# Kernel tuning notes

Hardware: AMD Instinct MI355X
Metric: run time of the kernel (lower is better)

Reference implementation:

```python
"""One inference step (prompt group + sample group) of a 2-layer hybrid recurrent decoder trunk.

Each layer (post-norm, DeepNorm residual scaling):
  z = x @ w_in (one combined input projection, columns split among all branches and gates)
  A: RG-LRU branch  (width-4 causal depthwise conv -> RG-LRU recurrence) * gelu(gate branch)
  B: short gated conv branch  B * conv_w3(C * h)
  C: S5 diagonal complex SSM (groups of 16 channels -> 64-dim complex state per group),
     Re(C state) + D u, then gelu + GLU
  each branch projected to D_MODEL, merged by per-channel sigmoid gates from z, then w_out
  x = LN(alpha*x + mixer(x));  x = LN(alpha*x + sqrelu_mlp(x))

Inputs:
  x_prompt (BATCH, SEQ, D_MODEL), x_sample (DEC_BATCH, DEC_SEQ, D_MODEL)
  state_lru_conv (DEPTH, DEC_BATCH, 3, LRU_WIDTH)   last 3 pre-conv rows of the RG-LRU branch
  state_lru_h    (DEPTH, DEC_BATCH, LRU_WIDTH)      RG-LRU hidden state
  state_sconv    (DEPTH, DEC_BATCH, 2, SC_WIDTH)    last 2 rows of C*h (short-conv input)
  state_ssm_re   (DEPTH, DEC_BATCH, SSM_GROUPS, SSM_STATE)  S5 state, real part
  state_ssm_im   (DEPTH, DEC_BATCH, SSM_GROUPS, SSM_STATE)  S5 state, imaginary part
  then the per-layer weights (leading DEPTH axis).
Outputs (tuple):
  y_prompt (BATCH, SEQ, D_MODEL), y_sample (DEC_BATCH, DEC_SEQ, D_MODEL),
  new_lru_conv_p (DEPTH, BATCH, 3, LRU_WIDTH), new_lru_h_p (DEPTH, BATCH, LRU_WIDTH),
  new_sconv_p (DEPTH, BATCH, 2, SC_WIDTH), new_ssm_re_p / new_ssm_im_p (DEPTH, BATCH, SSM_GROUPS, SSM_STATE),
  new_lru_conv_s (DEPTH, DEC_BATCH, 3, LRU_WIDTH), new_lru_h_s (DEPTH, DEC_BATCH, LRU_WIDTH),
  new_sconv_s (DEPTH, DEC_BATCH, 2, SC_WIDTH), new_ssm_re_s / new_ssm_im_s (DEPTH, DEC_BATCH, SSM_GROUPS, SSM_STATE)
"""
import math
import jax, jax.numpy as jnp
from jax import lax

D_MODEL = 1024
BATCH = 8
SEQ = 2048
DEPTH = 2
DEC_BATCH = 128
DEC_SEQ = 4

LRU_WIDTH = D_MODEL // 2
LRU_HEADS = 8
LRU_HEAD_DIM = LRU_WIDTH // LRU_HEADS
LRU_CONV = 4
LRU_C = 8.0
SC_WIDTH = D_MODEL // 2
SC_CONV = 3
SSM_WIDTH = D_MODEL // 2
SSM_GROUP = 16
SSM_GROUPS = SSM_WIDTH // SSM_GROUP
SSM_STATE = 64
N_BRANCH = 3
D_FF = 4 * D_MODEL
N_IN = 2 * LRU_WIDTH + 3 * SC_WIDTH + SSM_WIDTH + N_BRANCH * D_MODEL
SPLITS = [LRU_WIDTH, 2 * LRU_WIDTH, 2 * LRU_WIDTH + SC_WIDTH, 2 * LRU_WIDTH + 2 * SC_WIDTH,
          2 * LRU_WIDTH + 3 * SC_WIDTH, 2 * LRU_WIDTH + 3 * SC_WIDTH + SSM_WIDTH]
ALPHA = (2 * DEPTH) ** 0.25
BETA = (8 * DEPTH) ** -0.25
LN_EPS = 1e-5


F32 = jnp.float32


def layer_norm(x, g, b):
    xf = x.astype(F32)
    mu = jnp.mean(xf, axis=-1, keepdims=True)
    var = jnp.mean(jnp.square(xf - mu), axis=-1, keepdims=True)
    y = (xf - mu) * lax.rsqrt(var + LN_EPS) * g.astype(F32) + b.astype(F32)
    return y.astype(x.dtype)


def causal_conv(u, buf, w):
    K = w.shape[0]
    L = u.shape[1]
    up = jnp.concatenate([buf.astype(u.dtype), u], axis=1)
    out = up[:, 0:L] * w[0]
    for k in range(1, K):
        out = out + up[:, k:k + L] * w[k]
    return out, up[:, -(K - 1):]


def real_linear_scan(a, b, h0):
    def comb(e1, e2):
        a1, b1 = e1
        a2, b2 = e2
        return a1 * a2, a2 * b1 + b2
    A, B = lax.associative_scan(comb, (a, b), axis=1)
    h = A * h0[:, None] + B
    return h, h[:, -1]


def complex_linear_scan(a_re, a_im, b_re, b_im, h0_re, h0_im):
    def comb(e1, e2):
        ar1, ai1, br1, bi1 = e1
        ar2, ai2, br2, bi2 = e2
        return (ar2 * ar1 - ai2 * ai1, ar2 * ai1 + ai2 * ar1,
                ar2 * br1 - ai2 * bi1 + br2, ar2 * bi1 + ai2 * br1 + bi2)
    Ar, Ai, Br, Bi = lax.associative_scan(comb, (a_re, a_im, b_re, b_im), axis=1)
    h0r = h0_re[:, None]
    h0i = h0_im[:, None]
    h_re = Ar * h0r - Ai * h0i + Br
    h_im = Ar * h0i + Ai * h0r + Bi
    return h_re, h_im


def mixer(x, lru_conv_buf, lru_h, sc_buf, ssm_re, ssm_im, p):
    bsz, L, _ = x.shape
    dt_ = x.dtype
    z = x @ p["w_in"]
    xa, ya, sb, sc, sh, us, gl = jnp.split(z, SPLITS, axis=-1)

    xa_c, new_lru_conv = causal_conv(xa, lru_conv_buf, p["conv_a_w"])
    xa_c = xa_c + p["conv_a_b"]
    xh = xa_c.reshape(bsz, L, LRU_HEADS, LRU_HEAD_DIM)
    gx = jax.nn.sigmoid(jnp.einsum('blhi,hij->blhj', xh, p["gate_x_w"]).reshape(bsz, L, LRU_WIDTH) + p["gate_x_b"])
    ga = jax.nn.sigmoid(jnp.einsum('blhi,hij->blhj', xh, p["gate_a_w"]).reshape(bsz, L, LRU_WIDTH) + p["gate_a_b"])
    log_a = -LRU_C * ga.astype(F32) * jax.nn.softplus(-p["lru_lambda"].astype(F32))
    a = jnp.exp(log_a)
    bx = jnp.sqrt(-jnp.expm1(2.0 * log_a)) * (gx * xa_c).astype(F32)
    h, h_last = real_linear_scan(a, bx, lru_h.astype(F32))
    out_a = (h.astype(dt_) * jax.nn.gelu(ya)) @ p["proj_a"]

    u = sc * sh
    cu, new_sc = causal_conv(u, sc_buf, p["conv_b_w"])
    out_b = (sb * cu) @ p["proj_b"]

    a_re = p["ssm_a_re"].astype(F32)
    a_im = p["ssm_a_im"].astype(F32)
    step = jnp.exp(p["ssm_log_dt"].astype(F32))
    mag = jnp.exp(step * a_re)
    abar_re = mag * jnp.cos(step * a_im)
    abar_im = mag * jnp.sin(step * a_im)
    den = a_re * a_re + a_im * a_im
    nr = abar_re - 1.0
    ni = abar_im
    coef_re = (nr * a_re + ni * a_im) / den
    coef_im = (ni * a_re - nr * a_im) / den
    b_re = p["ssm_b_re"].astype(F32)
    b_im = p["ssm_b_im"].astype(F32)
    bbar_re = coef_re[..., None] * b_re - coef_im[..., None] * b_im
    bbar_im = coef_re[..., None] * b_im + coef_im[..., None] * b_re
    uf = us.astype(F32)
    ug = uf.reshape(bsz, L, SSM_GROUPS, SSM_GROUP)
    bu_re = jnp.einsum('blgc,gpc->blgp', ug, bbar_re)
    bu_im = jnp.einsum('blgc,gpc->blgp', ug, bbar_im)
    h_re, h_im = complex_linear_scan(jnp.broadcast_to(abar_re, bu_re.shape),
                                     jnp.broadcast_to(abar_im, bu_im.shape),
                                     bu_re, bu_im, ssm_re.astype(F32), ssm_im.astype(F32))
    y = (jnp.einsum('blgp,gcp->blgc', h_re, p["ssm_c_re"].astype(F32))
         - jnp.einsum('blgp,gcp->blgc', h_im, p["ssm_c_im"].astype(F32)))
    y = y.reshape(bsz, L, SSM_WIDTH) + p["ssm_d"].astype(F32) * uf
    zc = jax.nn.gelu(y).astype(dt_)
    out_c = (zc * jax.nn.sigmoid(zc @ p["glu_w"] + p["glu_b"])) @ p["proj_c"]

    g = jax.nn.sigmoid(gl).reshape(bsz, L, N_BRANCH, D_MODEL)
    m = g[:, :, 0] * out_a + g[:, :, 1] * out_b + g[:, :, 2] * out_c
    out = m @ p["w_out"]
    new_states = (new_lru_conv.astype(lru_conv_buf.dtype), h_last.astype(lru_h.dtype),
                  new_sc.astype(sc_buf.dtype), h_re[:, -1].astype(ssm_re.dtype),
                  h_im[:, -1].astype(ssm_im.dtype))
    return out, new_states


def trunk_layer(x, lru_conv_buf, lru_h, sc_buf, ssm_re, ssm_im, p):
    m, st = mixer(x, lru_conv_buf, lru_h, sc_buf, ssm_re, ssm_im, p)
    x = layer_norm(ALPHA * x + m, p["ln1_g"], p["ln1_b"])
    f = jnp.square(jax.nn.relu(x @ p["mlp_up"])) @ p["mlp_down"]
    x = layer_norm(ALPHA * x + f, p["ln2_g"], p["ln2_b"])
    return x, st


def setup_inputs(seed: int = 0) -> dict:
    key = jax.random.key(seed)
    ks = jax.random.split(key, 40)
    nrm = lambda k, s, sc: jax.random.normal(k, s, F32) * sc
    rad = jax.random.uniform(ks[12], (DEPTH, LRU_WIDTH), F32, 0.9, 0.999)
    n_idx = jnp.arange(SSM_STATE, dtype=F32)
    lo, hi = math.log(0.001), math.log(0.1)
    return {
        "x_prompt": nrm(ks[0], (BATCH, SEQ, D_MODEL), 1.0),
        "x_sample": nrm(ks[1], (DEC_BATCH, DEC_SEQ, D_MODEL), 1.0),
        "state_lru_conv": nrm(ks[2], (DEPTH, DEC_BATCH, LRU_CONV - 1, LRU_WIDTH), 1.0),
        "state_lru_h": nrm(ks[3], (DEPTH, DEC_BATCH, LRU_WIDTH), 0.5),
        "state_sconv": nrm(ks[4], (DEPTH, DEC_BATCH, SC_CONV - 1, SC_WIDTH), 0.5),
        "state_ssm_re": nrm(ks[5], (DEPTH, DEC_BATCH, SSM_GROUPS, SSM_STATE), 0.3),
        "state_ssm_im": nrm(ks[6], (DEPTH, DEC_BATCH, SSM_GROUPS, SSM_STATE), 0.3),
        "w_in": nrm(ks[7], (DEPTH, D_MODEL, N_IN), D_MODEL ** -0.5),
        "conv_a_w": nrm(ks[8], (DEPTH, LRU_CONV, LRU_WIDTH), LRU_CONV ** -0.5),
        "conv_a_b": nrm(ks[9], (DEPTH, LRU_WIDTH), 0.01),
        "gate_x_w": nrm(ks[10], (DEPTH, LRU_HEADS, LRU_HEAD_DIM, LRU_HEAD_DIM), LRU_HEAD_DIM ** -0.5),
        "gate_x_b": nrm(ks[11], (DEPTH, LRU_WIDTH), 0.01),
        "gate_a_w": nrm(ks[13], (DEPTH, LRU_HEADS, LRU_HEAD_DIM, LRU_HEAD_DIM), LRU_HEAD_DIM ** -0.5),
        "gate_a_b": nrm(ks[14], (DEPTH, LRU_WIDTH), 0.01),
        "lru_lambda": jnp.log(rad) - jnp.log1p(-rad),
        "conv_b_w": nrm(ks[15], (DEPTH, SC_CONV, SC_WIDTH), SC_CONV ** -0.5),
        "ssm_a_re": -0.5 + nrm(ks[16], (DEPTH, SSM_GROUPS, SSM_STATE), 0.01),
        "ssm_a_im": math.pi * n_idx + nrm(ks[17], (DEPTH, SSM_GROUPS, SSM_STATE), 0.01),
        "ssm_log_dt": lo + (hi - lo) * jax.random.uniform(ks[18], (DEPTH, SSM_GROUPS, SSM_STATE), F32),
        "ssm_b_re": nrm(ks[19], (DEPTH, SSM_GROUPS, SSM_STATE, SSM_GROUP), (2 * SSM_GROUP) ** -0.5),
        "ssm_b_im": nrm(ks[20], (DEPTH, SSM_GROUPS, SSM_STATE, SSM_GROUP), (2 * SSM_GROUP) ** -0.5),
        "ssm_c_re": nrm(ks[21], (DEPTH, SSM_GROUPS, SSM_GROUP, SSM_STATE), (2 * SSM_STATE) ** -0.5),
        "ssm_c_im": nrm(ks[22], (DEPTH, SSM_GROUPS, SSM_GROUP, SSM_STATE), (2 * SSM_STATE) ** -0.5),
        "ssm_d": nrm(ks[23], (DEPTH, SSM_WIDTH), 1.0),
        "glu_w": nrm(ks[24], (DEPTH, SSM_WIDTH, SSM_WIDTH), SSM_WIDTH ** -0.5),
        "glu_b": nrm(ks[25], (DEPTH, SSM_WIDTH), 0.01),
        "proj_a": nrm(ks[26], (DEPTH, LRU_WIDTH, D_MODEL), LRU_WIDTH ** -0.5),
        "proj_b": nrm(ks[27], (DEPTH, SC_WIDTH, D_MODEL), SC_WIDTH ** -0.5),
        "proj_c": nrm(ks[28], (DEPTH, SSM_WIDTH, D_MODEL), SSM_WIDTH ** -0.5),
        "w_out": nrm(ks[29], (DEPTH, D_MODEL, D_MODEL), BETA * D_MODEL ** -0.5),
        "ln1_g": 1.0 + nrm(ks[30], (DEPTH, D_MODEL), 0.01),
        "ln1_b": nrm(ks[31], (DEPTH, D_MODEL), 0.01),
        "mlp_up": nrm(ks[32], (DEPTH, D_MODEL, D_FF), D_MODEL ** -0.5),
        "mlp_down": nrm(ks[33], (DEPTH, D_FF, D_MODEL), BETA * D_FF ** -0.5),
        "ln2_g": 1.0 + nrm(ks[34], (DEPTH, D_MODEL), 0.01),
        "ln2_b": nrm(ks[35], (DEPTH, D_MODEL), 0.01),
    }


def reference(x_prompt, x_sample, state_lru_conv, state_lru_h, state_sconv, state_ssm_re, state_ssm_im,
              w_in, conv_a_w, conv_a_b, gate_x_w, gate_x_b, gate_a_w, gate_a_b, lru_lambda, conv_b_w,
              ssm_a_re, ssm_a_im, ssm_log_dt, ssm_b_re, ssm_b_im, ssm_c_re, ssm_c_im, ssm_d, glu_w, glu_b,
              proj_a, proj_b, proj_c, w_out, ln1_g, ln1_b, mlp_up, mlp_down, ln2_g, ln2_b):
    dt_ = x_prompt.dtype
    z_lru_conv = jnp.zeros((BATCH, LRU_CONV - 1, LRU_WIDTH), dt_)
    z_lru_h = jnp.zeros((BATCH, LRU_WIDTH), dt_)
    z_sconv = jnp.zeros((BATCH, SC_CONV - 1, SC_WIDTH), dt_)
    z_ssm = jnp.zeros((BATCH, SSM_GROUPS, SSM_STATE), dt_)

    yp, ys = x_prompt, x_sample
    sp = [[] for _ in range(5)]
    ss = [[] for _ in range(5)]
    for i in range(DEPTH):
        p = {
            "w_in": w_in[i], "conv_a_w": conv_a_w[i], "conv_a_b": conv_a_b[i],
            "gate_x_w": gate_x_w[i], "gate_x_b": gate_x_b[i], "gate_a_w": gate_a_w[i],
            "gate_a_b": gate_a_b[i], "lru_lambda": lru_lambda[i], "conv_b_w": conv_b_w[i],
            "ssm_a_re": ssm_a_re[i], "ssm_a_im": ssm_a_im[i], "ssm_log_dt": ssm_log_dt[i],
            "ssm_b_re": ssm_b_re[i], "ssm_b_im": ssm_b_im[i], "ssm_c_re": ssm_c_re[i],
            "ssm_c_im": ssm_c_im[i], "ssm_d": ssm_d[i], "glu_w": glu_w[i], "glu_b": glu_b[i],
            "proj_a": proj_a[i], "proj_b": proj_b[i], "proj_c": proj_c[i], "w_out": w_out[i],
            "ln1_g": ln1_g[i], "ln1_b": ln1_b[i], "mlp_up": mlp_up[i], "mlp_down": mlp_down[i],
            "ln2_g": ln2_g[i], "ln2_b": ln2_b[i],
        }
        yp, stp = trunk_layer(yp, z_lru_conv, z_lru_h, z_sconv, z_ssm, z_ssm, p)
        ys, sts = trunk_layer(ys, state_lru_conv[i], state_lru_h[i], state_sconv[i],
                              state_ssm_re[i], state_ssm_im[i], p)
        for j in range(5):
            sp[j].append(stp[j])
            ss[j].append(sts[j])
    new_lru_conv_p = jnp.stack(sp[0], 0)
    new_lru_h_p = jnp.stack(sp[1], 0)
    new_sconv_p = jnp.stack(sp[2], 0)
    new_ssm_re_p = jnp.stack(sp[3], 0)
    new_ssm_im_p = jnp.stack(sp[4], 0)
    new_lru_conv_s = jnp.stack(ss[0], 0)
    new_lru_h_s = jnp.stack(ss[1], 0)
    new_sconv_s = jnp.stack(ss[2], 0)
    new_ssm_re_s = jnp.stack(ss[3], 0)
    new_ssm_im_s = jnp.stack(ss[4], 0)
    return (yp, ys, new_lru_conv_p, new_lru_h_p, new_sconv_p, new_ssm_re_p, new_ssm_im_p,
            new_lru_conv_s, new_lru_h_s, new_sconv_s, new_ssm_re_s, new_ssm_im_s)
```

## Files before the change

### kernel.hip

```cpp
#include <hip/hip_runtime.h>
#include <hip/hip_cooperative_groups.h>
#include <cstdio>
namespace cg = cooperative_groups;
#define REP_GEMM 1
#define REP_ELEM 1
#define REP_SYNC 1
#define GSYNC() do { for (int _s = 0; _s < REP_SYNC; ++_s) { bar_n += (unsigned)G; gbar(bar_ctr, bar_n); } } while (0)

#define LAS __attribute__((address_space(3)))
typedef unsigned short bf16_t;
typedef short bf16x8 __attribute__((ext_vector_type(8)));
typedef float f32x4 __attribute__((ext_vector_type(4)));
typedef float f32x2 __attribute__((ext_vector_type(2)));
typedef unsigned u32x4 __attribute__((ext_vector_type(4)));
typedef unsigned u32x2 __attribute__((ext_vector_type(2)));

constexpr int MP = 16384, MS = 512, M = MP + MS, D = 1024, NIN = 6144, BW = 512, DFF = 4096;
constexpr int NTHR = 512;
constexpr float ALPHA = 1.41421356237f;
constexpr float LN_EPS = 1e-5f;

constexpr size_t S17 = (size_t)M * 512 * 2;
constexpr size_t OFF_WUP = 0;
constexpr size_t OFF_WDOWN = OFF_WUP + (size_t)4096 * 1024 * 2;
constexpr size_t OFF_R = OFF_WDOWN + (size_t)4096 * 1024 * 2;
constexpr size_t OFF_XB = OFF_R + 4 * S17;
constexpr size_t OFF_BIG = OFF_XB + 2 * S17;
constexpr size_t OFF_H = OFF_BIG;
constexpr size_t OFF_WIN = OFF_BIG;
constexpr size_t OFF_WP = OFF_WIN + (size_t)6144 * 1024 * 2;
constexpr size_t OFF_WGLU = OFF_WP + (size_t)3 * 1024 * 512 * 2;
constexpr size_t OFF_WOUT = OFF_WGLU + (size_t)512 * 512 * 2;
constexpr size_t OFF_WGATE = OFF_WOUT + (size_t)1024 * 1024 * 2;
constexpr size_t OFF_W1T = OFF_WGATE + (size_t)1024 * 512 * 2;
constexpr size_t OFF_WYT = OFF_W1T + (size_t)32 * 128 * 256 * 2;
constexpr size_t OFF_GL8 = OFF_WYT + (size_t)32 * 256 * 384 * 2;
constexpr size_t OFF_YA = OFF_GL8 + (size_t)M * 3072;
constexpr size_t OFF_APACK = OFF_YA + S17;
constexpr size_t OFF_S = OFF_APACK + (size_t)32 * 1024 * 384 * 2;
constexpr size_t OFF_MB = OFF_APACK;
constexpr size_t OFF_USS = OFF_S + (size_t)32 * 1024 * 128 * 4;
constexpr size_t OFF_CAR = OFF_USS + (size_t)512 * 512 * 2;
constexpr size_t OFF_BAR = OFF_CAR + (size_t)8 * 32 * 512 * 8;
constexpr size_t OFF_PD = OFF_BAR + 256;
constexpr size_t OFF_PW = OFF_GL8;
constexpr size_t PART_STRIDE = (size_t)MS * 1024;
constexpr size_t WS_END = OFF_PD + 3 * PART_STRIDE * 4;
static_assert(OFF_PD >= OFF_H + (size_t)M * 4096 * 2, "down partials must not overlap h");
static_assert(WS_END <= (size_t)268435456, "workspace map exceeds 256 MiB");
static_assert(OFF_MB + (size_t)M * 1024 * 2 <= OFF_USS, "m overlay");
static_assert(OFF_H + (size_t)M * 4096 * 2 <= (size_t)268435456, "h overlay");

constexpr size_t O_Y = 0;
constexpr size_t O_LCP = (size_t)M * 1024;
constexpr size_t O_LHP = O_LCP + 2 * 8 * 3 * 512;
constexpr size_t O_SCP = O_LHP + 2 * 8 * 512;
constexpr size_t O_SRP = O_SCP + 2 * 8 * 2 * 512;
constexpr size_t O_SIP = O_SRP + 2 * 8 * 2048;
constexpr size_t O_LCS = O_SIP + 2 * 8 * 2048;
constexpr size_t O_LHS = O_LCS + 2 * 128 * 3 * 512;
constexpr size_t O_SCS = O_LHS + 2 * 128 * 512;
constexpr size_t O_SRS = O_SCS + 2 * 128 * 2 * 512;
constexpr size_t O_SIS = O_SRS + 2 * 128 * 2048;

struct Args { const float* in[36]; float* out; unsigned char* ws; };
typedef const __attribute__((address_space(4))) Args* AP;
__device__ __forceinline__ AP ld_args() {
#if defined(__HIP_DEVICE_COMPILE__)
    auto p = __builtin_amdgcn_kernarg_segment_ptr();
    asm volatile("" : "+s"(p));
    return (AP)p;
#else
    return nullptr;
#endif
}
enum { I_XP = 0, I_XS, I_SLC, I_SLH, I_SSC, I_SSR, I_SSI, I_WIN, I_CAW, I_CAB, I_GXW, I_GXB, I_GAW, I_GAB, I_LAM, I_CBW, I_SAR, I_SAI, I_SDT,
       I_SBR, I_SBI, I_SCR, I_SCI, I_SD, I_GLW, I_GLB, I_PA, I_PB, I_PC, I_WO, I_L1G, I_L1B, I_UP, I_DN, I_L2G, I_L2B };

__device__ __forceinline__ unsigned cvt_pk_bf16(float lo, float hi) { unsigned r; asm volatile("v_cvt_pk_bf16_f32 %0, %1, %2" : "=v"(r) : "v"(lo), "v"(hi)); return r; }
__device__ __forceinline__ bf16_t f2bf(float f) { return (bf16_t)(cvt_pk_bf16(f, 0.f) & 0xffffu); }
__device__ __forceinline__ float bf2f(unsigned short b) { return __uint_as_float(((unsigned)b) << 16); }
__device__ __forceinline__ float bflo(unsigned w) { return __uint_as_float(w << 16); }
__device__ __forceinline__ float bfhi(unsigned w) { return __uint_as_float(w & 0xffff0000u); }
__device__ __forceinline__ float sigm(float x) { return 1.0f / (1.0f + __expf(-x)); }
__device__ __forceinline__ float gelu_t(float x) { const float u = 0.7978845608f * (x + 0.044715f * x * x * x); return x / (1.0f + __expf(-2.0f * u)); }
__device__ __forceinline__ u32x4 pack8(const f32x4 a, const f32x4 b) { u32x4 w; w.x = cvt_pk_bf16(a[0], a[1]); w.y = cvt_pk_bf16(a[2], a[3]); w.z = cvt_pk_bf16(b[0], b[1]); w.w = cvt_pk_bf16(b[2], b[3]); return w; }
__device__ __forceinline__ void unpack8(const u32x4 w, float (&f)[8]) { f[0] = bflo(w.x); f[1] = bfhi(w.x); f[2] = bflo(w.y); f[3] = bfhi(w.y); f[4] = bflo(w.z); f[5] = bfhi(w.z); f[6] = bflo(w.w); f[7] = bfhi(w.w); }

__device__ __forceinline__ int otid() { int t = threadIdx.x; asm volatile("" : "+v"(t)); return t; }

__device__ __forceinline__ void gbar(unsigned* ctr, unsigned target) {
    asm volatile("s_waitcnt vmcnt(0)" ::: "memory");
    __syncthreads();
    if (threadIdx.x == 0) {
        __builtin_amdgcn_fence(__ATOMIC_RELEASE, "agent");
        asm volatile("s_waitcnt vmcnt(0)" ::: "memory");
        __hip_atomic_fetch_add(ctr, 1u, __ATOMIC_RELAXED, __HIP_MEMORY_SCOPE_AGENT);
        while (__hip_atomic_load(ctr, __ATOMIC_RELAXED, __HIP_MEMORY_SCOPE_AGENT) < target) __builtin_amdgcn_s_sleep(1);
        __builtin_amdgcn_fence(__ATOMIC_ACQUIRE, "agent");
        asm volatile("s_waitcnt vmcnt(0)" ::: "memory");
    }
    __syncthreads();
}

constexpr int BM = 256, BK = 64, HALF = 128, HTB = HALF * BK * 2, STAGE_BYTES = 8 * HTB;
__device__ __forceinline__ int lds_byte(int r, int c) { const int st = (r >> 4) * 2 + (c >> 5), rr = r & 15, cc = c & 31, ob = rr * 64 + cc * 2; return st * 1024 + (ob ^ (((ob >> 9) & 1) << 5)); }
__device__ __forceinline__ void stage_rc(int b, int& R, int& C) { const int st = b / 1024, sb = b % 1024, swz = sb ^ (((sb >> 9) & 1) << 5); R = (st >> 1) * 16 + swz / 64; C = (st & 1) * 32 + (swz % 64) / 2; }
__device__ __forceinline__ int perm32(int rho) { const int n = rho >> 4, i = rho & 15; return 8 * (i >> 2) + 4 * n + (i & 3); }
struct Unit { int pm, pn, z; };
__device__ __forceinline__ void tile_map(int L, int nM, int nN, int& pm, int& pn) {
    const int nwg = nM * nN; int wgid = L;
    { const int q = nwg / 8, r = nwg % 8, xcd = wgid % 8, off = wgid / 8; wgid = (xcd < r ? xcd * (q + 1) : r * (q + 1) + (xcd - r) * q) + off; }
    const int nig = 8 * nN, gid = wgid / nig, fm = gid * 8, gsz = (nM - fm) < 8 ? (nM - fm) : 8;
    pm = fm + ((wgid % nig) % gsz); pn = (wgid % nig) / gsz;
}

template <class P>
__device__ __forceinline__ void gemm_phase(LAS unsigned char* lds, const P& p) {
    const int tid = otid(), wid = __builtin_amdgcn_readfirstlane(tid >> 6), lane = tid & 63, wr = wid >> 2, wc = wid & 3, fr = lane & 15, fq = lane >> 4;
    unsigned voffA[2], voffB[2];
#pragma unroll
    for (int i = 0; i < 2; ++i) { int R, C; stage_rc(tid * 16 + i * 8192, R, C); const int Rb = P::PERM ? ((R & ~31) + perm32(R & 31)) : R;
        voffA[i] = (unsigned)(R * p.lda + C) * 2u; voffB[i] = (unsigned)(Rb * p.ldb + C) * 2u; }
    const size_t kstep = (size_t)(BK * 2);
    const size_t hA = (size_t)HALF * p.lda * 2, hB = (size_t)HALF * p.ldb * 2;
    const unsigned ldsw = (unsigned)wid * 1024u;
    const int aoff = lds_byte(wr * 64 + fr, fq * 8), boff = lds_byte(wc * 32 + fr, fq * 8);
#define PG8_SA(b, h) (((b) * 2 + (h)) * HTB)
#define PG8_SB(b, h) ((4 + (b) * 2 + (h)) * HTB)
#define PG8_STAGE(bufoff, gbase, voff) do { _Pragma("unroll") for (int _i = 0; _i < 2; ++_i) \
        __builtin_amdgcn_global_load_lds((const unsigned*)((const char*)(gbase) + (voff)[_i]), (LAS unsigned*)(lds + (bufoff) + ldsw + _i * 8192), 16, 0, 0); } while (0)
#define PG8_LDA(dst, b, h) do { _Pragma("unroll") for (int m = 0; m < 4; ++m) _Pragma("unroll") for (int k = 0; k < 2; ++k) dst[m][k] = *(const LAS bf16x8*)(lds + PG8_SA(b, h) + aoff + m * 2048 + k * 1024); } while (0)
#define PG8_LDB(dst, b, h) do { _Pragma("unroll") for (int n = 0; n < 2; ++n) _Pragma("unroll") for (int k = 0; k < 2; ++k) dst[n][k] = *(const LAS bf16x8*)(lds + PG8_SB(b, h) + boff + n * 2048 + k * 1024); } while (0)
#define PG8_MMA(ai, bj, At, Bt) do { __builtin_amdgcn_s_setprio(1); _Pragma("unroll") for (int m = 0; m < 4; ++m) _Pragma("unroll") for (int n = 0; n < 2; ++n) _Pragma("unroll") for (int k = 0; k < 2; ++k) \
        acc[ai][bj][m][n] = __builtin_amdgcn_mfma_f32_16x16x32_bf16(Bt[n][k], At[m][k], acc[ai][bj][m][n], 0, 0, 0); __builtin_amdgcn_s_setprio(0); } while (0)
#define PG8_WAIT_V(n) asm volatile("s_waitcnt vmcnt(" #n ")" ::: "memory")
#define PG8_WAIT_L(n) asm volatile("s_waitcnt lgkmcnt(" #n ")" ::: "memory")
#define PG8_BAR __builtin_amdgcn_s_barrier()
#define PG8_SCHED __builtin_amdgcn_sched_barrier(0)
    Unit cur, nxt; int ui = 0;
    if (!p.next(0, cur)) return;
    f32x4 acc[2][2][4][2];
#pragma unroll
    for (int a = 0; a < 2; ++a)
#pragma unroll
        for (int b = 0; b < 2; ++b)
#pragma unroll
            for (int m = 0; m < 4; ++m)
#pragma unroll
                for (int n = 0; n < 2; ++n) acc[a][b][m][n] = (f32x4){0.f, 0.f, 0.f, 0.f};
    bf16x8 At[4][2], B0[2][2], B1[2][2];
    const char* cA = p.aptr(cur); const char* cB = p.bptr(cur);
    PG8_STAGE(PG8_SB(0, 0), cB, voffB); PG8_STAGE(PG8_SA(0, 0), cA, voffA); PG8_STAGE(PG8_SB(0, 1), cB + hB, voffB); PG8_STAGE(PG8_SA(0, 1), cA + hA, voffA);
    if (wr == 1) PG8_BAR;
    PG8_WAIT_V(4); PG8_BAR;
    PG8_STAGE(PG8_SB(1, 0), cB + kstep, voffB); PG8_STAGE(PG8_SA(1, 0), cA + kstep, voffA); PG8_STAGE(PG8_SB(1, 1), cB + hB + kstep, voffB);
    PG8_WAIT_V(6); PG8_BAR;
    for (;;) {
        const bool has_next = p.next(ui + 1, nxt);
        const int nt = p.nt(cur);
        const char* nA = has_next ? p.aptr(nxt) : cA; const char* nB = has_next ? p.bptr(nxt) : cB;
        for (int t = 0; t < nt; t += 2) {
            const bool last = (t == nt - 2);
            const char* a1 = cA + (size_t)(t + 1) * kstep;
            const char* a2 = last ? nA : cA + (size_t)(t + 2) * kstep; const char* b2 = last ? nB : cB + (size_t)(t + 2) * kstep;
            const char* a3 = a2 + kstep; const char* b3 = b2 + kstep;
            PG8_LDB(B0, 0, 0); PG8_SCHED; PG8_LDA(At, 0, 0); PG8_STAGE(PG8_SA(1, 1), a1 + hA, voffA);
            PG8_WAIT_L(8); PG8_BAR; PG8_WAIT_L(0); PG8_MMA(0, 0, At, B0); PG8_BAR; PG8_SCHED;
            PG8_LDB(B1, 0, 1); PG8_STAGE(PG8_SB(0, 0), b2, voffB);
            PG8_BAR; PG8_WAIT_L(0); PG8_MMA(0, 1, At, B1); PG8_BAR;
            PG8_LDA(At, 0, 1); PG8_STAGE(PG8_SA(0, 0), a2, voffA);
            PG8_BAR; PG8_WAIT_L(0); PG8_MMA(1, 0, At, B0); PG8_BAR; PG8_SCHED;
            PG8_STAGE(PG8_SB(0, 1), b2 + hB, voffB);
            PG8_WAIT_V(6); PG8_BAR; PG8_MMA(1, 1, At, B1); PG8_BAR;
            PG8_LDB(B0, 1, 0); PG8_SCHED; PG8_LDA(At, 1, 0); PG8_STAGE(PG8_SA(0, 1), a2 + hA, voffA);
            PG8_WAIT_L(8); PG8_BAR; PG8_WAIT_L(0); PG8_MMA(0, 0, At, B0); PG8_BAR; PG8_SCHED;
            PG8_LDB(B1, 1, 1); PG8_STAGE(PG8_SB(1, 0), b3, voffB);
            PG8_BAR; PG8_WAIT_L(0); PG8_MMA(0, 1, At, B1); PG8_BAR;
            PG8_LDA(At, 1, 1); PG8_STAGE(PG8_SA(1, 0), a3, voffA);
            PG8_BAR; PG8_WAIT_L(0); PG8_MMA(1, 0, At, B0); PG8_BAR; PG8_SCHED;
            PG8_STAGE(PG8_SB(1, 1), b3 + hB, voffB);
            PG8_WAIT_V(6); PG8_BAR; PG8_MMA(1, 1, At, B1); PG8_BAR;
        }
        const bool rst = p.epi(acc, cur, wr, wc, fr, fq);
        if (!has_next) break;
        if (rst) {
#pragma unroll
            for (int a = 0; a < 2; ++a)
#pragma unroll
                for (int b = 0; b < 2; ++b)
#pragma unroll
                    for (int m = 0; m < 4; ++m)
#pragma unroll
                        for (int n = 0; n < 2; ++n) acc[a][b][m][n] = (f32x4){0.f, 0.f, 0.f, 0.f};
        }
        cur = nxt; cA = nA; cB = nB; ++ui;
    }
    PG8_WAIT_V(0);
    if (wr == 0) PG8_BAR;
    PG8_BAR;
#undef PG8_SA
#undef PG8_SB
#undef PG8_STAGE
#undef PG8_LDA
#undef PG8_LDB
#undef PG8_MMA
#undef PG8_WAIT_V
#undef PG8_WAIT_L
#undef PG8_BAR
#undef PG8_SCHED
}
typedef f32x4 Acc[2][2][4][2];

struct PG1 {
    __device__ __forceinline__ int nt(const Unit&) const { return K / BK; }
    static constexpr bool PERM = true;
    int K, lda, ldb, G, c;
    const bf16_t* A; const bf16_t* Bt;
    bf16_t *xa, *ya, *sb, *sc, *sh, *apack, *uss; unsigned char* gl8;
    __device__ __forceinline__ bool next(int i, Unit& u) const { const long L = (long)i * G + c; if (L >= 66 * 24) return false; tile_map((int)L, 66, 24, u.pm, u.pn); u.z = 0; return true; }
    __device__ __forceinline__ const char* aptr(const Unit& u) const { return (const char*)A + (size_t)u.pm * 256 * 1024 * 2; }
    __device__ __forceinline__ const char* bptr(const Unit& u) const { return (const char*)Bt + (size_t)u.pn * 256 * 1024 * 2; }
    __device__ __forceinline__ bool epi(Acc& acc, const Unit& u, int wr, int wc, int fr, int fq) const {
        const int pn = u.pn;
        if (pn < 10) {
            const int b = pn >> 1; bf16_t* base = b == 0 ? xa : b == 1 ? ya : b == 2 ? sb : b == 3 ? sc : sh;
#pragma unroll
            for (int ai = 0; ai < 2; ++ai)
#pragma unroll
                for (int m = 0; m < 4; ++m) { const size_t r = (size_t)u.pm * 256 + ai * 128 + wr * 64 + m * 16 + fr;
#pragma unroll
                    for (int bj = 0; bj < 2; ++bj) { const int col = (pn & 1) * 256 + bj * 128 + wc * 32 + 8 * fq;
                        *(u32x4*)(base + r * 512 + col) = pack8(acc[ai][bj][m][0], acc[ai][bj][m][1]); } }
        } else if (pn < 12) {
#pragma unroll
            for (int ai = 0; ai < 2; ++ai)
#pragma unroll
                for (int m = 0; m < 4; ++m) { const int r = u.pm * 256 + ai * 128 + wr * 64 + m * 16 + fr;
#pragma unroll
                    for (int bj = 0; bj < 2; ++bj) { const int cc = (pn - 10) * 256 + bj * 128 + wc * 32 + 8 * fq;
                        bf16_t* dst = (u.pm < 64) ? apack + ((size_t)((cc >> 4) * 1024 + (r >> 4)) * 384 + 128 + (r & 15) * 16 + (cc & 15)) : uss + (size_t)(r - MP) * 512 + cc;
                        *(u32x4*)dst = pack8(acc[ai][bj][m][0], acc[ai][bj][m][1]); } }
        } else {
#pragma unroll
            for (int ai = 0; ai < 2; ++ai)
#pragma unroll
                for (int m = 0; m < 4; ++m) { const size_t r = (size_t)u.pm * 256 + ai * 128 + wr * 64 + m * 16 + fr;
#pragma unroll
                    for (int bj = 0; bj < 2; ++bj) { const int col = (pn - 12) * 256 + bj * 128 + wc * 32 + 8 * fq;
                        unsigned q[8];
#pragma unroll
                        for (int n = 0; n < 2; ++n)
#pragma unroll
                            for (int j = 0; j < 4; ++j) { int v = (int)(sigm(acc[ai][bj][m][n][j]) * 256.0f); v = v < 0 ? 0 : (v > 255 ? 255 : v); q[n * 4 + j] = (unsigned)v; }
                        u32x2 w; w.x = q[0] | (q[1] << 8) | (q[2] << 16) | (q[3] << 24); w.y = q[4] | (q[5] << 8) | (q[6] << 16) | (q[7] << 24);
                        *(u32x2*)(gl8 + r * 3072 + col) = w; } }
        }
        return true;
    }
};

struct PGate {
    __device__ __forceinline__ int nt(const Unit&) const { return K / BK; }
    static constexpr bool PERM = false;
    int K, lda, ldb, G, c;
    const bf16_t* A; const bf16_t* Bt;
    const float *gxb, *gab, *lam; float* aout; bf16_t* bxout;
    __device__ __forceinline__ bool next(int i, Unit& u) const { const long L = (long)i * G + c; if (L >= 66 * 4) return false; tile_map((int)L, 66, 4, u.pm, u.pn); u.z = 0; return true; }
    __device__ __forceinline__ const char* aptr(const Unit& u) const { return (const char*)A + (size_t)u.pm * 256 * 512 * 2; }
    __device__ __forceinline__ const char* bptr(const Unit& u) const { return (const char*)Bt + (size_t)u.pn * 256 * 512 * 2; }
    __device__ __forceinline__ bool epi(Acc& acc, const Unit& u, int wr, int wc, int fr, int fq) const {
#pragma unroll
        for (int n = 0; n < 2; ++n) {
            const int ch0 = u.pn * 128 + wc * 32 + n * 16 + 4 * fq;
            const f32x4 bx4 = *(const f32x4*)(gxb + ch0), ba4 = *(const f32x4*)(gab + ch0), lm4 = *(const f32x4*)(lam + ch0);
            f32x4 kk;
#pragma unroll
            for (int j = 0; j < 4; ++j) kk[j] = -8.0f * log1pf(expf(-lm4[j]));
#pragma unroll
            for (int ai = 0; ai < 2; ++ai)
#pragma unroll
                for (int m = 0; m < 4; ++m) { const size_t r = (size_t)u.pm * 256 + ai * 128 + wr * 64 + m * 16 + fr;
                    const u32x2 xw = *(const u32x2*)(A + r * 512 + ch0);
                    const float xc[4] = {bflo(xw.x), bfhi(xw.x), bflo(xw.y), bfhi(xw.y)};
                    f32x4 av; float bv[4];
#pragma unroll
                    for (int j = 0; j < 4; ++j) { const float gx = sigm(acc[ai][0][m][n][j] + bx4[j]), ga = sigm(acc[ai][1][m][n][j] + ba4[j]);
                        const float la = kk[j] * ga; av[j] = __expf(la); bv[j] = __builtin_amdgcn_sqrtf(fmaxf(1.0f - av[j] * av[j], 0.f)) * gx * xc[j]; }
                    *(f32x4*)(aout + r * 512 + ch0) = av;
                    u32x2 w; w.x = cvt_pk_bf16(bv[0], bv[1]); w.y = cvt_pk_bf16(bv[2], bv[3]);
                    *(u32x2*)(bxout + r * 512 + ch0) = w; }
        }
        return true;
    }
};

struct PY {
    __device__ __forceinline__ int nt(const Unit&) const { return K / BK; }
    static constexpr bool PERM = true;
    int K, lda, ldb, G, c;
    const bf16_t* apack; const bf16_t* wyt; const float* dvec; bf16_t* zc;
    __device__ __forceinline__ bool next(int i, Unit& u) const { const long L = (long)i * G + c; if (L >= 128) return false; u.pm = (int)L; u.pn = (int)L >> 2; u.z = 0; return true; }
    __device__ __forceinline__ const char* aptr(const Unit& u) const { return (const char*)apack + (size_t)u.pm * 256 * 384 * 2; }
    __device__ __forceinline__ const char* bptr(const Unit& u) const { return (const char*)wyt + (size_t)u.pn * 256 * 384 * 2; }
    __device__ __forceinline__ bool epi(Acc& acc, const Unit& u, int wr, int wc, int fr, int fq) const {
        const int g = u.pn;
#pragma unroll
        for (int bj = 0; bj < 2; ++bj) {
            const int n0 = bj * 128 + wc * 32 + 8 * fq, ti = n0 >> 4, c0 = n0 & 15;
            const f32x4 d0 = *(const f32x4*)(dvec + g * 16 + c0), d1 = *(const f32x4*)(dvec + g * 16 + c0 + 4);
#pragma unroll
            for (int ai = 0; ai < 2; ++ai)
#pragma unroll
                for (int m = 0; m < 4; ++m) { const int rr = (u.pm & 3) * 256 + ai * 128 + wr * 64 + m * 16 + fr;
                    const u32x4 uw = *(const u32x4*)(apack + ((size_t)(g * 1024 + rr) * 384 + 128 + n0));
                    float uf[8]; unpack8(uw, uf);
                    f32x4 y0, y1;
#pragma unroll
                    for (int j = 0; j < 4; ++j) { y0[j] = gelu_t(acc[ai][bj][m][0][j] + d0[j] * uf[j]); y1[j] = gelu_t(acc[ai][bj][m][1][j] + d1[j] * uf[4 + j]); }
                    const size_t tok = (size_t)(rr >> 7) * 2048 + (rr & 127) * 16 + ti;
                    *(u32x4*)(zc + tok * 512 + g * 16 + c0) = pack8(y0, y1); }
        }
        return true;
    }
};

struct PGlu {
    __device__ __forceinline__ int nt(const Unit&) const { return K / BK; }
    static constexpr bool PERM = true;
    int K, lda, ldb, G, c;
    const bf16_t* A; const bf16_t* Bt; const float* bias; bf16_t* out;
    __device__ __forceinline__ bool next(int i, Unit& u) const { const long L = (long)i * G + c; if (L >= 66 * 2) return false; tile_map((int)L, 66, 2, u.pm, u.pn); u.z = 0; return true; }
    __device__ __forceinline__ const char* aptr(const Unit& u) const { return (const char*)A + (size_t)u.pm * 256 * 512 * 2; }
    __device__ __forceinline__ const char* bptr(const Unit& u) const { return (const char*)Bt + (size_t)u.pn * 256 * 512 * 2; }
    __device__ __forceinline__ bool epi(Acc& acc, const Unit& u, int wr, int wc, int fr, int fq) const {
#pragma unroll
        for (int bj = 0; bj < 2; ++bj) {
            const int col = u.pn * 256 + bj * 128 + wc * 32 + 8 * fq;
            const f32x4 b0 = *(const f32x4*)(bias + col), b1 = *(const f32x4*)(bias + col + 4);
#pragma unroll
            for (int ai = 0; ai < 2; ++ai)
#pragma unroll
                for (int m = 0; m < 4; ++m) { const size_t r = (size_t)u.pm * 256 + ai * 128 + wr * 64 + m * 16 + fr;
                    const u32x4 zw = *(const u32x4*)(A + r * 512 + col); float zf[8]; unpack8(zw, zf);
                    f32x4 y0, y1;
#pragma unroll
                    for (int j = 0; j < 4; ++j) { y0[j] = zf[j] * sigm(acc[ai][bj][m][0][j] + b0[j]); y1[j] = zf[4 + j] * sigm(acc[ai][bj][m][1][j] + b1[j]); }
                    *(u32x4*)(out + r * 512 + col) = pack8(y0, y1); }
        }
        return true;
    }
};

struct PMerge {
    __device__ __forceinline__ int nt(const Unit&) const { return K / BK; }
    static constexpr bool PERM = true;
    int K, lda, ldb, G, c;
    const bf16_t* a0; const bf16_t* wp; const unsigned char* gl8; bf16_t* mb;
    __device__ __forceinline__ bool next(int i, Unit& u) const { const int ti = i / 3; const long L = (long)ti * G + c; if (L >= 66 * 4) return false; tile_map((int)L, 66, 4, u.pm, u.pn); u.z = i - ti * 3; return true; }
    __device__ __forceinline__ const char* aptr(const Unit& u) const { const size_t off = (u.z == 2) ? (OFF_XB + S17 - OFF_R) : (size_t)u.z * S17; return (const char*)a0 + off + (size_t)u.pm * 256 * 512 * 2; }
    __device__ __forceinline__ const char* bptr(const Unit& u) const { return (const char*)wp + ((size_t)u.z * 1024 + (size_t)u.pn * 256) * 512 * 2; }
    __device__ __forceinline__ bool epi(Acc& acc, const Unit& u, int wr, int wc, int fr, int fq) const {
        const int br = u.z;
#pragma unroll
        for (int ai = 0; ai < 2; ++ai)
#pragma unroll
            for (int m = 0; m < 4; ++m) { const size_t r = (size_t)u.pm * 256 + ai * 128 + wr * 64 + m * 16 + fr;
#pragma unroll
                for (int bj = 0; bj < 2; ++bj) { const int col = u.pn * 256 + bj * 128 + wc * 32 + 8 * fq;
                    const u32x2 qc = *(const u32x2*)(gl8 + r * 3072 + br * 1024 + col);
                    if (br < 2) {
                        const u32x2 qn = *(const u32x2*)(gl8 + r * 3072 + (br + 1) * 1024 + col);
#pragma unroll
                        for (int j = 0; j < 4; ++j) {
                            const float gc0 = (float)((qc.x >> (8 * j)) & 255u) + 0.5f, gn0 = (float)((qn.x >> (8 * j)) & 255u) + 0.5f;
                            const float gc1 = (float)((qc.y >> (8 * j)) & 255u) + 0.5f, gn1 = (float)((qn.y >> (8 * j)) & 255u) + 0.5f;
                            acc[ai][bj][m][0][j] *= gc0 / gn0; acc[ai][bj][m][1][j] *= gc1 / gn1; }
                    } else {
                        f32x4 y0, y1;
#pragma unroll
                        for (int j = 0; j < 4; ++j) {
                            y0[j] = acc[ai][bj][m][0][j] * (((float)((qc.x >> (8 * j)) & 255u) + 0.5f) * (1.0f / 256.0f));
                            y1[j] = acc[ai][bj][m][1][j] * (((float)((qc.y >> (8 * j)) & 255u) + 0.5f) * (1.0f / 256.0f)); }
                        *(u32x4*)(mb + r * 1024 + col) = pack8(y0, y1);
                    } } }
        return br == 2;
    }
};

struct PWout {
    static constexpr bool PERM = false;
    int K, lda, ldb, G, c;
    const bf16_t* A; const bf16_t* Bt; const float* xp; const float* xs; float* R; float* part;
    __device__ __forceinline__ int nt(const Unit& u) const { return u.z < 0 ? 16 : 4; }
    __device__ __forceinline__ bool next(int i, Unit& u) const {
        const int nP = c < 256 ? (256 - c + G - 1) / G : 0;
        if (i < nP) { tile_map(i * G + c, 64, 4, u.pm, u.pn); u.z = -1; return true; }
        const int j = (i - nP) * G + c; if (j >= 32) return false;
        u.pm = 64 + (j >> 4); u.pn = (j >> 2) & 3; u.z = j & 3; return true; }
    __device__ __forceinline__ const char* aptr(const Unit& u) const { return (const char*)A + (size_t)u.pm * 256 * 1024 * 2 + (u.z < 0 ? 0 : u.z * 512); }
    __device__ __forceinline__ const char* bptr(const Unit& u) const { return (const char*)Bt + (size_t)u.pn * 256 * 1024 * 2 + (u.z < 0 ? 0 : u.z * 512); }
    __device__ __forceinline__ bool epi(Acc& acc, const Unit& u, int wr, int wc, int fr, int fq) const {
        const float* xsrc = (u.pm < 64) ? xp + (size_t)u.pm * 256 * 1024 : xs + (size_t)(u.pm - 64) * 256 * 1024;
#pragma unroll
        for (int ai = 0; ai < 2; ++ai)
#pragma unroll
            for (int m = 0; m < 4; ++m) { const int rl = ai * 128 + wr * 64 + m * 16 + fr; const size_t r = (size_t)u.pm * 256 + rl;
#pragma unroll
                for (int bj = 0; bj < 2; ++bj)
#pragma unroll
                    for (int n = 0; n < 2; ++n) { const int col = u.pn * 256 + bj * 128 + wc * 32 + n * 16 + 4 * fq;
                        float* pp = R + r * 1024 + col;
                        if (u.z <= 0) { const f32x4 xv = *(const f32x4*)(xsrc + (size_t)rl * 1024 + col); *(f32x4*)pp = xv * ALPHA + acc[ai][bj][m][n]; }
                        else *(f32x4*)(part + (size_t)(u.z - 1) * PART_STRIDE + (r - MP) * 1024 + col) = acc[ai][bj][m][n]; } }
        return true;
    }
};

struct PUp {
    __device__ __forceinline__ int nt(const Unit&) const { return K / BK; }
    static constexpr bool PERM = true;
    int K, lda, ldb, G, c;
    const bf16_t* A; const bf16_t* Bt; bf16_t* h;
    __device__ __forceinline__ bool next(int i, Unit& u) const { const long L = (long)i * G + c; if (L >= 66 * 16) return false; tile_map((int)L, 66, 16, u.pm, u.pn); u.z = 0; return true; }
    __device__ __forceinline__ const char* aptr(const Unit& u) const { return (const char*)A + (size_t)u.pm * 256 * 1024 * 2; }
    __device__ __forceinline__ const char* bptr(const Unit& u) const { return (const char*)Bt + (size_t)u.pn * 256 * 1024 * 2; }
    __device__ __forceinline__ bool epi(Acc& acc, const Unit& u, int wr, int wc, int fr, int fq) const {
#pragma unroll
        for (int ai = 0; ai < 2; ++ai)
#pragma unroll
            for (int m = 0; m < 4; ++m) { const size_t r = (size_t)u.pm * 256 + ai * 128 + wr * 64 + m * 16 + fr;
#pragma unroll
                for (int bj = 0; bj < 2; ++bj) { const int col = u.pn * 256 + bj * 128 + wc * 32 + 8 * fq;
                    f32x4 y0, y1;
#pragma unroll
                    for (int j = 0; j < 4; ++j) { const float v0 = fmaxf(acc[ai][bj][m][0][j], 0.f), v1 = fmaxf(acc[ai][bj][m][1][j], 0.f); y0[j] = v0 * v0; y1[j] = v1 * v1; }
                    *(u32x4*)(h + r * 4096 + col) = pack8(y0, y1); } }
        return true;
    }
};

struct PDown {
    static constexpr bool PERM = false;
    int K, lda, ldb, G, c;
    const bf16_t* A; const bf16_t* Bt; float* R; float* part;
    __device__ __forceinline__ int nt(const Unit& u) const { return u.z < 0 ? 64 : 16; }
    __device__ __forceinline__ bool next(int i, Unit& u) const {
        const int nP = c < 256 ? (256 - c + G - 1) / G : 0;
        if (i < nP) { tile_map(i * G + c, 64, 4, u.pm, u.pn); u.z = -1; return true; }
        const int j = (i - nP) * G + c; if (j >= 32) return false;
        u.pm = 64 + (j >> 4); u.pn = (j >> 2) & 3; u.z = j & 3; return true; }
    __device__ __forceinline__ const char* aptr(const Unit& u) const { return (const char*)A + (size_t)u.pm * 256 * 4096 * 2 + (u.z < 0 ? 0 : u.z * 2048); }
    __device__ __forceinline__ const char* bptr(const Unit& u) const { return (const char*)Bt + (size_t)u.pn * 256 * 4096 * 2 + (u.z < 0 ? 0 : u.z * 2048); }
    __device__ __forceinline__ bool epi(Acc& acc, const Unit& u, int wr, int wc, int fr, int fq) const {
#pragma unroll
        for (int ai = 0; ai < 2; ++ai)
#pragma unroll
            for (int m = 0; m < 4; ++m) { const size_t r = (size_t)u.pm * 256 + ai * 128 + wr * 64 + m * 16 + fr;
#pragma unroll
                for (int bj = 0; bj < 2; ++bj)
#pragma unroll
                    for (int n = 0; n < 2; ++n) { const int col = u.pn * 256 + bj * 128 + wc * 32 + n * 16 + 4 * fq;
                        float* pp = R + r * 1024 + col;
                        if (u.z <= 0) { const f32x4 xv = *(const f32x4*)pp; *(f32x4*)pp = xv + acc[ai][bj][m][n]; }
                        else *(f32x4*)(part + (size_t)(u.z - 1) * PART_STRIDE + (r - MP) * 1024 + col) = acc[ai][bj][m][n]; } }
        return true;
    }
};

__device__ __forceinline__ void tconv_tile4(const float* W, bf16_t* Wt, int K, int N, int tk, int tn4, float* sm) {
    const int tid = otid(), r = tid >> 3, c8 = (tid & 7) * 8;
    const float* src = W + (size_t)(tk * 64 + r) * N + tn4 * 256 + c8;
    f32x4 v[4][2];
#pragma unroll
    for (int q = 0; q < 4; ++q) { v[q][0] = *(const f32x4*)(src + q * 64); v[q][1] = *(const f32x4*)(src + q * 64 + 4); }
#pragma unroll
    for (int q = 0; q < 4; ++q)
#pragma unroll
        for (int j = 0; j < 4; ++j) { sm[q * 4160 + r * 65 + c8 + j] = v[q][0][j]; sm[q * 4160 + r * 65 + c8 + 4 + j] = v[q][1][j]; }
    __syncthreads();
    const int n = tid >> 3, k8 = (tid & 7) * 8;
#pragma unroll
    for (int q = 0; q < 4; ++q) { const float* t = sm + q * 4160;
        u32x4 w;
        w.x = cvt_pk_bf16(t[(k8 + 0) * 65 + n], t[(k8 + 1) * 65 + n]); w.y = cvt_pk_bf16(t[(k8 + 2) * 65 + n], t[(k8 + 3) * 65 + n]);
        w.z = cvt_pk_bf16(t[(k8 + 4) * 65 + n], t[(k8 + 5) * 65 + n]); w.w = cvt_pk_bf16(t[(k8 + 6) * 65 + n], t[(k8 + 7) * 65 + n]);
        *(u32x4*)(Wt + (size_t)(tn4 * 256 + q * 64 + n) * K + tk * 64 + k8) = w; }
    __syncthreads();
}

__device__ __forceinline__ void abar_pow(const float* are, const float* aim, const float* ldt, int sp, float e, float& pr, float& pi) {
    const float step = expf(ldt[sp]); const float x = e * step * are[sp], th = e * step * aim[sp];
    float s, c; sincosf(th, &s, &c); const float mg = expf(x); pr = mg * c; pi = mg * s;
}
__device__ __forceinline__ void ssm_coef(const float* are, const float* aim, const float* ldt, int sp, float& cr, float& ci) {
    const float step = expf(ldt[sp]); const float ar = are[sp], ai = aim[sp];
    const float x = step * ar, th = step * ai;
    float s, c; sincosf(th, &s, &c); const float em1 = expm1f(x); const float sh = sinf(0.5f * th);
    const float nr = em1 * c - 2.0f * sh * sh, ni = (em1 + 1.0f) * s;
    const float den = ar * ar + ai * ai;
    cr = (nr * ar + ni * ai) / den; ci = (ni * ar - nr * ai) / den;
}

__device__ __forceinline__ void prep_layer(AP a, int layer, float* sm) {
    unsigned char* ws = a->ws;
    const int G = gridDim.x;
    for (int t = blockIdx.x; t < 1072; t += G) {
        const float* W; bf16_t* Wt; int K, N, tt;
        if (t < 384) { tt = t; W = a->in[I_WIN] + (size_t)layer * 1024 * 6144; Wt = (bf16_t*)(ws + OFF_WIN); K = 1024; N = 6144; }
        else if (t < 480) { const int j = (t - 384) / 32; tt = (t - 384) % 32; W = a->in[I_PA + j] + (size_t)layer * 512 * 1024; Wt = (bf16_t*)(ws + OFF_WP) + (size_t)j * 1024 * 512; K = 512; N = 1024; }
        else if (t < 496) { tt = t - 480; W = a->in[I_GLW] + (size_t)layer * 512 * 512; Wt = (bf16_t*)(ws + OFF_WGLU); K = 512; N = 512; }
        else if (t < 560) { tt = t - 496; W = a->in[I_WO] + (size_t)layer * 1024 * 1024; Wt = (bf16_t*)(ws + OFF_WOUT); K = 1024; N = 1024; }
        else if (t < 816) { tt = t - 560; W = a->in[I_UP] + (size_t)layer * 1024 * 4096; Wt = (bf16_t*)(ws + OFF_WUP); K = 1024; N = 4096; }
        else { tt = t - 816; W = a->in[I_DN] + (size_t)layer * 4096 * 1024; Wt = (bf16_t*)(ws + OFF_WDOWN); K = 4096; N = 1024; }
        const int ntn = N / 256; tconv_tile4(W, Wt, K, N, tt / ntn, tt % ntn, sm);
    }
    const int gt = blockIdx.x * NTHR + otid(), GT = G * NTHR;
    {
        bf16_t* wg = (bf16_t*)(ws + OFF_WGATE);
        for (int idx = gt; idx < 1024 * 64; idx += GT) {
            const int n = idx >> 6, k0 = (idx & 63) * 8; const int pn = n >> 8, bj = (n >> 7) & 1, ch = pn * 128 + (n & 127), hd = ch >> 6, j = ch & 63;
            u32x4 w = (u32x4){0u, 0u, 0u, 0u};
            if ((k0 >> 6) == hd) { const float* src = a->in[bj ? I_GAW : I_GXW] + (size_t)layer * 8 * 64 * 64 + (size_t)hd * 4096 + (size_t)(k0 & 63) * 64 + j;
                w.x = cvt_pk_bf16(src[0], src[64]); w.y = cvt_pk_bf16(src[128], src[192]); w.z = cvt_pk_bf16(src[256], src[320]); w.w = cvt_pk_bf16(src[384], src[448]); }
            *(u32x4*)(wg + (size_t)n * 512 + k0) = w;
        }
    }
    const float* are = a->in[I_SAR] + layer * 2048; const float* aim = a->in[I_SAI] + layer * 2048; const float* ldt = a->in[I_SDT] + layer * 2048;
    const float* bre = a->in[I_SBR] + layer * 32768; const float* bim = a->in[I_SBI] + layer * 32768;
    const float* cre = a->in[I_SCR] + layer * 32768; const float* cim = a->in[I_SCI] + layer * 32768;
    {
        bf16_t* w1 = (bf16_t*)(ws + OFF_W1T);
        for (int idx = gt; idx < 32 * 128 * 32; idx += GT) {
            const int g = idx >> 12, n = (idx >> 5) & 127, k0 = (idx & 31) * 8, j = k0 >> 4, c0 = k0 & 15, p = n & 63, part = n >> 6, sp = g * 64 + p;
            float pr, pi, cr, ci; abar_pow(are, aim, ldt, sp, (float)(15 - j), pr, pi); ssm_coef(are, aim, ldt, sp, cr, ci);
            const float qr = pr * cr - pi * ci, qi = pr * ci + pi * cr;
            float o[8];
#pragma unroll
            for (int q = 0; q < 8; ++q) { const float br = bre[sp * 16 + c0 + q], bi = bim[sp * 16 + c0 + q]; o[q] = part ? (qr * bi + qi * br) : (qr * br - qi * bi); }
            u32x4 w; w.x = cvt_pk_bf16(o[0], o[1]); w.y = cvt_pk_bf16(o[2], o[3]); w.z = cvt_pk_bf16(o[4], o[5]); w.w = cvt_pk_bf16(o[6], o[7]);
            *(u32x4*)(w1 + ((size_t)(g * 128 + n) * 256 + k0)) = w;
        }
    }
    {
        bf16_t* wy = (bf16_t*)(ws + OFF_WYT);
        for (int idx = gt; idx < 32 * 256 * 16; idx += GT) {
            const int g = idx >> 12, n = (idx >> 4) & 255, k0 = (idx & 15) * 8, i = n >> 4, c = n & 15, part = k0 >> 6, p0 = k0 & 63;
            float o[8];
#pragma unroll
            for (int q = 0; q < 8; ++q) { const int p = p0 + q, sp = g * 64 + p; float pr, pi; abar_pow(are, aim, ldt, sp, (float)(i + 1), pr, pi);
                const float xr = cre[(g * 16 + c) * 64 + p], xi = cim[(g * 16 + c) * 64 + p];
                o[q] = part ? -(xr * pi + xi * pr) : (xr * pr - xi * pi); }
            u32x4 w; w.x = cvt_pk_bf16(o[0], o[1]); w.y = cvt_pk_bf16(o[2], o[3]); w.z = cvt_pk_bf16(o[4], o[5]); w.w = cvt_pk_bf16(o[6], o[7]);
            *(u32x4*)(wy + ((size_t)(g * 256 + n) * 384 + k0)) = w;
        }
        for (int idx = gt; idx < 32 * 256 * 4; idx += GT) {
            const int pq = idx & 3, c2 = (idx >> 2) & 15, c = (idx >> 6) & 15, g = idx >> 10;
            float km[16];
#pragma unroll
            for (int d = 0; d < 16; ++d) km[d] = 0.f;
            for (int pp = 0; pp < 16; ++pp) { const int p = pq * 16 + pp, sp = g * 64 + p; float ar, ai, cr, ci; abar_pow(are, aim, ldt, sp, 1.0f, ar, ai); ssm_coef(are, aim, ldt, sp, cr, ci);
                const float br = bre[sp * 16 + c2], bi = bim[sp * 16 + c2];
                const float bbr = cr * br - ci * bi, bbi = cr * bi + ci * br;
                const float xr = cre[(g * 16 + c) * 64 + p], xi = cim[(g * 16 + c) * 64 + p];
                float tr = xr * bbr - xi * bbi, ti = xr * bbi + xi * bbr;
#pragma unroll
                for (int d = 0; d < 16; ++d) { km[d] += tr; const float nr = tr * ar - ti * ai, ni = tr * ai + ti * ar; tr = nr; ti = ni; } }
#pragma unroll
            for (int d = 0; d < 16; ++d) { km[d] += __shfl_xor(km[d], 1); km[d] += __shfl_xor(km[d], 2); }
#pragma unroll
            for (int d = 0; d < 16; ++d) if ((d & 3) == pq) { const bf16_t kb = f2bf(km[d]);
                for (int i = d; i < 16; ++i) wy[(size_t)(g * 256 + i * 16 + c) * 384 + 128 + (i - d) * 16 + c2] = kb;
                if (d > 0) for (int i = 0; i < 16 - d; ++i) wy[(size_t)(g * 256 + i * 16 + c) * 384 + 128 + (i + d) * 16 + c2] = (bf16_t)0; }
        }
    }
}

__device__ __forceinline__ void prep_x(AP a) {
    bf16_t* xb = (bf16_t*)(a->ws + OFF_XB);
    const int gt = blockIdx.x * NTHR + otid(), GT = gridDim.x * NTHR;
    for (int idx = gt; idx < M * 128; idx += GT) {
        const size_t e = (size_t)idx * 8; const float* src = e < (size_t)MP * 1024 ? a->in[I_XP] + e : a->in[I_XS] + (e - (size_t)MP * 1024);
        const f32x4 v0 = *(const f32x4*)src, v1 = *(const f32x4*)(src + 4);
        *(u32x4*)(xb + e) = pack8(v0, v1);
    }
}

__device__ __forceinline__ void conv_phase(AP a, int layer) {
    unsigned char* ws = a->ws;
    const bf16_t* xa = (const bf16_t*)(ws + OFF_R); bf16_t* sb = (bf16_t*)(ws + OFF_R + S17);
    const bf16_t* sc = (const bf16_t*)(ws + OFF_R + 2 * S17); const bf16_t* sh = (const bf16_t*)(ws + OFF_R + 3 * S17);
    bf16_t* xac = (bf16_t*)(ws + OFF_XB);
    const float* caw = a->in[I_CAW] + layer * 4 * 512; const float* cab = a->in[I_CAB] + layer * 512; const float* cbw = a->in[I_CBW] + layer * 3 * 512;
    const int gt = blockIdx.x * NTHR + otid(), GT = gridDim.x * NTHR;
    for (int idx = gt; idx < (2048 + 128) * 64; idx += GT) {
        const int seg = idx >> 6, c0 = (idx & 63) * 8;
        const bool prompt = seg < 2048;
        int row0, nrows;
        float x0[8], x1[8], x2[8], u1[8], u2[8];
        if (prompt) { row0 = seg * 8; nrows = 8; const bool first = (seg & 255) == 0;
            if (first) {
#pragma unroll
                for (int j = 0; j < 8; ++j) { x0[j] = 0.f; x1[j] = 0.f; x2[j] = 0.f; u1[j] = 0.f; u2[j] = 0.f; }
            } else {
                unpack8(*(const u32x4*)(xa + (size_t)(row0 - 3) * 512 + c0), x0); unpack8(*(const u32x4*)(xa + (size_t)(row0 - 2) * 512 + c0), x1); unpack8(*(const u32x4*)(xa + (size_t)(row0 - 1) * 512 + c0), x2);
                float s1[8], s2[8];
                unpack8(*(const u32x4*)(sc + (size_t)(row0 - 2) * 512 + c0), u1); unpack8(*(const u32x4*)(sh + (size_t)(row0 - 2) * 512 + c0), s1);
                unpack8(*(const u32x4*)(sc + (size_t)(row0 - 1) * 512 + c0), u2); unpack8(*(const u32x4*)(sh + (size_t)(row0 - 1) * 512 + c0), s2);
#pragma unroll
                for (int j = 0; j < 8; ++j) { u1[j] *= s1[j]; u2[j] *= s2[j]; }
            }
        } else { const int b = seg - 2048; row0 = MP + b * 4; nrows = 4;
            const float* lc = a->in[I_SLC] + ((size_t)(layer * 128 + b) * 3) * 512 + c0; const float* scs = a->in[I_SSC] + ((size_t)(layer * 128 + b) * 2) * 512 + c0;
#pragma unroll
            for (int j = 0; j < 8; ++j) { x0[j] = lc[j]; x1[j] = lc[512 + j]; x2[j] = lc[1024 + j]; u1[j] = scs[j]; u2[j] = scs[512 + j]; }
        }
        float w0[8], w1[8], w2[8], w3[8], wb[8], v0[8], v1[8], v2[8];
#pragma unroll
        for (int j = 0; j < 8; ++j) { w0[j] = caw[c0 + j]; w1[j] = caw[512 + c0 + j]; w2[j] = caw[1024 + c0 + j]; w3[j] = caw[1536 + c0 + j]; wb[j] = cab[c0 + j];
            v0[j] = cbw[c0 + j]; v1[j] = cbw[512 + c0 + j]; v2[j] = cbw[1024 + c0 + j]; }
        for (int t0 = 0; t0 < nrows; t0 += 2) {
            u32x4 lx[2], lc[2], lh[2], lb[2];
#pragma unroll
            for (int k = 0; k < 2; ++k) { const size_t off = (size_t)(row0 + t0 + k) * 512 + c0;
                lx[k] = *(const u32x4*)(xa + off); lc[k] = *(const u32x4*)(sc + off); lh[k] = *(const u32x4*)(sh + off); lb[k] = *(const u32x4*)(sb + off); }
#pragma unroll
            for (int k = 0; k < 2; ++k) { const size_t off = (size_t)(row0 + t0 + k) * 512 + c0;
                float xv[8], scv[8], shv[8], sbv[8];
                unpack8(lx[k], xv); unpack8(lc[k], scv); unpack8(lh[k], shv); unpack8(lb[k], sbv);
                f32x4 o0, o1, q0, q1;
#pragma unroll
                for (int j = 0; j < 8; ++j) {
                    const float o = w0[j] * x0[j] + w1[j] * x1[j] + w2[j] * x2[j] + w3[j] * xv[j] + wb[j];
                    const float uu = scv[j] * shv[j]; const float cu = v0[j] * u1[j] + v1[j] * u2[j] + v2[j] * uu; const float bi = sbv[j] * cu;
                    if (j < 4) { o0[j] = o; q0[j] = bi; } else { o1[j - 4] = o; q1[j - 4] = bi; }
                    x0[j] = x1[j]; x1[j] = x2[j]; x2[j] = xv[j]; u1[j] = u2[j]; u2[j] = uu;
                }
                *(u32x4*)(xac + off) = pack8(o0, o1);
                *(u32x4*)(sb + off) = pack8(q0, q1); }
        }
        if (prompt) { if ((seg & 255) == 255) { const int b = seg >> 8;
                float* o1 = a->out + O_LCP + ((size_t)(layer * 8 + b) * 3) * 512 + c0; float* o2 = a->out + O_SCP + ((size_t)(layer * 8 + b) * 2) * 512 + c0;
#pragma unroll
                for (int j = 0; j < 8; ++j) { o1[j] = x0[j]; o1[512 + j] = x1[j]; o1[1024 + j] = x2[j]; o2[j] = u1[j]; o2[512 + j] = u2[j]; } }
        } else { const int b = seg - 2048;
            float* o1 = a->out + O_LCS + ((size_t)(layer * 128 + b) * 3) * 512 + c0; float* o2 = a->out + O_SCS + ((size_t)(layer * 128 + b) * 2) * 512 + c0;
#pragma unroll
            for (int j = 0; j < 8; ++j) { o1[j] = x0[j]; o1[512 + j] = x1[j]; o1[1024 + j] = x2[j]; o2[j] = u1[j]; o2[512 + j] = u2[j]; }
        }
    }
}

__device__ __forceinline__ void ssm_s_gemm(AP a) {
    const bf16_t* apack = (const bf16_t*)(a->ws + OFF_APACK); const bf16_t* w1 = (const bf16_t*)(a->ws + OFF_W1T); float* S = (float*)(a->ws + OFF_S);
    const int tid_ = otid(); const int lane = tid_ & 63, wv = blockIdx.x * 8 + (tid_ >> 6), NW = gridDim.x * 8;
    const int lr = lane & 15, kq = lane >> 4;
    for (int t = wv; t < 1024; t += NW) {
        const int g = t >> 5, rt = (t >> 1) & 15, ct = t & 1;
        f32x4 acc[4][4];
#pragma unroll
        for (int i = 0; i < 4; ++i)
#pragma unroll
            for (int j = 0; j < 4; ++j) acc[i][j] = (f32x4){0.f, 0.f, 0.f, 0.f};
        const bf16_t* ab = apack + ((size_t)(g * 1024 + rt * 64 + lr) * 384 + 128 + kq * 8);
        const bf16_t* bb = w1 + ((size_t)(g * 128 + ct * 64 + lr) * 256 + kq * 8);
#pragma unroll 2
        for (int ks = 0; ks < 8; ++ks) {
            bf16x8 af[4], bf[4];
#pragma unroll
            for (int i = 0; i < 4; ++i) { af[i] = *(const bf16x8*)(ab + (size_t)i * 16 * 384 + ks * 32); bf[i] = *(const bf16x8*)(bb + (size_t)i * 16 * 256 + ks * 32); }
#pragma unroll
            for (int i = 0; i < 4; ++i)
#pragma unroll
                for (int j = 0; j < 4; ++j) acc[i][j] = __builtin_amdgcn_mfma_f32_16x16x32_bf16(af[i], bf[j], acc[i][j], 0, 0, 0);
        }
#pragma unroll
        for (int i = 0; i < 4; ++i)
#pragma unroll
            for (int j = 0; j < 4; ++j)
#pragma unroll
                for (int q = 0; q < 4; ++q) S[(size_t)(g * 1024 + rt * 64 + i * 16 + kq * 4 + q) * 128 + ct * 64 + j * 16 + lr] = acc[i][j][q];
    }
}

__device__ __forceinline__ void ssm_carry(AP a, int layer, float* sm) {
    bf16_t* apack = (bf16_t*)(a->ws + OFF_APACK); const float* S = (const float*)(a->ws + OFF_S);
    const int tid = otid(), p = tid & 63, seg = tid >> 6;
    for (int pair = blockIdx.x; pair < 256; pair += gridDim.x) {
        const int b = pair >> 5, g = pair & 31, sp = g * 64 + p;
        float ar, ai, Ar, Ai;
        abar_pow(a->in[I_SAR] + layer * 2048, a->in[I_SAI] + layer * 2048, a->in[I_SDT] + layer * 2048, sp, 16.0f, ar, ai);
        abar_pow(a->in[I_SAR] + layer * 2048, a->in[I_SAI] + layer * 2048, a->in[I_SDT] + layer * 2048, sp, 256.0f, Ar, Ai);
        const size_t rbase = (size_t)g * 1024 + b * 128 + seg * 16;
        float sr[16], si[16];
#pragma unroll
        for (int j = 0; j < 16; ++j) { sr[j] = S[(rbase + j) * 128 + p]; si[j] = S[(rbase + j) * 128 + 64 + p]; }
        float hr = 0.f, hi = 0.f;
#pragma unroll
        for (int j = 0; j < 16; ++j) { const float nr = ar * hr - ai * hi + sr[j], ni = ar * hi + ai * hr + si[j]; sr[j] = hr; si[j] = hi; hr = nr; hi = ni; }
        sm[seg * 128 + p] = hr; sm[seg * 128 + 64 + p] = hi;
        __syncthreads();
        float cr = 0.f, ci = 0.f;
        for (int s2 = 0; s2 < seg; ++s2) { const float er = sm[s2 * 128 + p], ei = sm[s2 * 128 + 64 + p]; const float nr = Ar * cr - Ai * ci + er, ni = Ar * ci + Ai * cr + ei; cr = nr; ci = ni; }
        if (seg == 7) { const float fr_ = Ar * cr - Ai * ci + hr, fi_ = Ar * ci + Ai * cr + hi;
            a->out[O_SRP + (size_t)(layer * 8 + b) * 2048 + sp] = fr_; a->out[O_SIP + (size_t)(layer * 8 + b) * 2048 + sp] = fi_; }
#pragma unroll
        for (int j = 0; j < 16; ++j) { apack[(rbase + j) * 384 + p] = f2bf(sr[j] + cr); apack[(rbase + j) * 384 + 64 + p] = f2bf(si[j] + ci);
            const float nr = ar * cr - ai * ci, ni = ar * ci + ai * cr; cr = nr; ci = ni; }
        __syncthreads();
    }
}

__device__ __forceinline__ void ssm_sample(AP a, int layer, int wv, int NW) {
    const bf16_t* uss = (const bf16_t*)(a->ws + OFF_USS); bf16_t* zc = (bf16_t*)(a->ws + OFF_XB);
    const float* are = a->in[I_SAR] + layer * 2048; const float* aim = a->in[I_SAI] + layer * 2048; const float* ldt = a->in[I_SDT] + layer * 2048;
    const float* bre = a->in[I_SBR] + layer * 32768; const float* bim = a->in[I_SBI] + layer * 32768;
    const float* cre = a->in[I_SCR] + layer * 32768; const float* cim = a->in[I_SCI] + layer * 32768; const float* dv = a->in[I_SD] + layer * 512;
    const int lane = otid() & 63;
    for (int t = wv; t < 128 * 32; t += NW) {
        const int b = t >> 5, g = t & 31, sp = g * 64 + lane;
        float ar, ai, cr, ci; abar_pow(are, aim, ldt, sp, 1.0f, ar, ai); ssm_coef(are, aim, ldt, sp, cr, ci);
        float bbr[16], bbi[16], xr[16], xi[16];
#pragma unroll
        for (int c = 0; c < 16; ++c) { const float br = bre[sp * 16 + c], bi = bim[sp * 16 + c]; bbr[c] = cr * br - ci * bi; bbi[c] = cr * bi + ci * br;
            xr[c] = cre[(g * 16 + c) * 64 + lane]; xi[c] = cim[(g * 16 + c) * 64 + lane]; }
        float hr = a->in[I_SSR][(size_t)(layer * 128 + b) * 2048 + sp], hi = a->in[I_SSI][(size_t)(layer * 128 + b) * 2048 + sp];
        const float dme = lane < 16 ? dv[g * 16 + lane] : 0.f;
        for (int tt = 0; tt < 4; ++tt) {
            const bf16_t* up = uss + (size_t)(b * 4 + tt) * 512 + g * 16;
            const u32x4 w0 = *(const u32x4*)up, w1 = *(const u32x4*)(up + 8);
            float u[16]; { float t0[8], t1[8]; unpack8(w0, t0); unpack8(w1, t1);
#pragma unroll
                for (int c = 0; c < 8; ++c) { u[c] = t0[c]; u[8 + c] = t1[c]; } }
            float br_ = 0.f, bi_ = 0.f;
#pragma unroll
            for (int c = 0; c < 16; ++c) { br_ += bbr[c] * u[c]; bi_ += bbi[c] * u[c]; }
            const float nr = ar * hr - ai * hi + br_, ni = ar * hi + ai * hr + bi_; hr = nr; hi = ni;
            float mine = 0.f, ume = 0.f;
#pragma unroll
            for (int c = 0; c < 16; ++c) { float y = xr[c] * hr - xi[c] * hi;
#pragma unroll
                for (int o = 32; o >= 1; o >>= 1) y += __shfl_xor(y, o);
                if (lane == c) { mine = y; ume = u[c]; } }
            if (lane < 16) zc[(size_t)(MP + b * 4 + tt) * 512 + g * 16 + lane] = f2bf(gelu_t(mine + dme * ume));
        }
        a->out[O_SRS + (size_t)(layer * 128 + b) * 2048 + sp] = hr; a->out[O_SIS + (size_t)(layer * 128 + b) * 2048 + sp] = hi;
    }
}

__device__ __forceinline__ void lru_local(AP a) {
    const float* av = (const float*)(a->ws + OFF_R + 2 * S17); const bf16_t* bx = (const bf16_t*)(a->ws + OFF_R); f32x2* car = (f32x2*)(a->ws + OFF_CAR);
    const int gt = blockIdx.x * NTHR + otid(), GT = gridDim.x * NTHR;
    for (int idx = gt; idx < 8 * 32 * 512; idx += GT) {
        const int c = idx & 511, sc = idx >> 9;
        const size_t base = (size_t)sc * 64 * 512 + c;
        float P = 1.f, h = 0.f;
        for (int t0 = 0; t0 < 64; t0 += 16) {
            float aa[16]; bf16_t bb[16];
#pragma unroll
            for (int j = 0; j < 16; ++j) { aa[j] = av[base + (size_t)(t0 + j) * 512]; bb[j] = bx[base + (size_t)(t0 + j) * 512]; }
#pragma unroll
            for (int j = 0; j < 16; ++j) { h = aa[j] * h + bf2f(bb[j]); P *= aa[j]; }
        }
        car[idx] = (f32x2){P, h};
    }
}
template <int B>
__device__ __forceinline__ float lru_run(const float* av, bf16_t* bx, const bf16_t* ya, size_t base, int n, float h) {
    for (int t0 = 0; t0 < n; t0 += B) {
        float aa[B]; bf16_t bb[B], yy[B];
#pragma unroll
        for (int j = 0; j < B; ++j) { const size_t o = base + (size_t)(t0 + j) * 512; aa[j] = av[o]; bb[j] = bx[o]; yy[j] = ya[o]; }
        bf16_t oo[B];
#pragma unroll
        for (int j = 0; j < B; ++j) { h = aa[j] * h + bf2f(bb[j]); oo[j] = f2bf(h * gelu_t(bf2f(yy[j]))); }
#pragma unroll
        for (int j = 0; j < B; ++j) bx[base + (size_t)(t0 + j) * 512] = oo[j];
    }
    return h;
}
__device__ __forceinline__ void lru_apply(AP a, int layer) {
    const float* av = (const float*)(a->ws + OFF_R + 2 * S17); bf16_t* bx = (bf16_t*)(a->ws + OFF_R); const f32x2* car = (const f32x2*)(a->ws + OFF_CAR);
    const bf16_t* ya = (const bf16_t*)(a->ws + OFF_YA);
    const int gt = blockIdx.x * NTHR + otid(), GT = gridDim.x * NTHR;
    for (int idx = gt; idx < 8 * 32 * 512 + 128 * 512; idx += GT) {
        if (idx < 8 * 32 * 512) {
            const int c = idx & 511, sc = idx >> 9, seq = sc >> 5, chunk = sc & 31;
            float h = 0.f;
            f32x2 ph[31];
#pragma unroll
            for (int k = 0; k < 31; ++k) ph[k] = car[(seq * 32 + (k < chunk ? k : 0)) * 512 + c];
#pragma unroll
            for (int k = 0; k < 31; ++k) if (k < chunk) h = ph[k].x * h + ph[k].y;
            h = lru_run<8>(av, bx, ya, (size_t)sc * 64 * 512 + c, 64, h);
            if (chunk == 31) a->out[O_LHP + (size_t)(layer * 8 + seq) * 512 + c] = h;
        } else {
            const int j = idx - 8 * 32 * 512, c = j & 511, b = j >> 9;
            float h = a->in[I_SLH][(size_t)(layer * 128 + b) * 512 + c];
            h = lru_run<4>(av, bx, ya, (size_t)(MP + b * 4) * 512 + c, 4, h);
            a->out[O_LHS + (size_t)(layer * 128 + b) * 512 + c] = h;
        }
    }
}

__device__ __forceinline__ void ln_phase(const float* src, float* dst32, bf16_t* dst16, const float* gam, const float* bet, const float scale32, const float* part) {
    const int tid_ = otid(); const int lane = tid_ & 63, wv = blockIdx.x * 8 + (tid_ >> 6), NW = gridDim.x * 8;
    for (int r0 = wv; r0 < M; r0 += 3 * NW) {
        f32x4 v[3][4];
#pragma unroll
        for (int k = 0; k < 3; ++k) { const int r = r0 + k * NW; const float* row = src + (size_t)(r < M ? r : r0) * 1024;
#pragma unroll
            for (int i = 0; i < 4; ++i) v[k][i] = *(const f32x4*)(row + i * 256 + lane * 4);
            if (r >= MP && r < M) {
#pragma unroll
                for (int q = 0; q < 3; ++q)
#pragma unroll
                    for (int i = 0; i < 4; ++i) v[k][i] += *(const f32x4*)(part + (size_t)q * PART_STRIDE + (size_t)(r - MP) * 1024 + i * 256 + lane * 4); } }
#pragma unroll
        for (int k = 0; k < 3; ++k) { const int r = r0 + k * NW;
            float s = 0.f;
#pragma unroll
            for (int i = 0; i < 4; ++i) s += (v[k][i][0] + v[k][i][1]) + (v[k][i][2] + v[k][i][3]);
#pragma unroll
            for (int o = 32; o >= 1; o >>= 1) s += __shfl_xor(s, o);
            const float mu = s * (1.0f / 1024.0f); float q = 0.f;
#pragma unroll
            for (int i = 0; i < 4; ++i) { const f32x4 d = v[k][i] - mu; q += (d[0] * d[0] + d[1] * d[1]) + (d[2] * d[2] + d[3] * d[3]); }
#pragma unroll
            for (int o = 32; o >= 1; o >>= 1) q += __shfl_xor(q, o);
            const float rs = rsqrtf(q * (1.0f / 1024.0f) + LN_EPS);
            if (r < M) {
#pragma unroll
                for (int i = 0; i < 4; ++i) { const int col = i * 256 + lane * 4; const f32x4 gg = *(const f32x4*)(gam + col), bb = *(const f32x4*)(bet + col);
                    const f32x4 y = (v[k][i] - mu) * rs * gg + bb;
                    *(f32x4*)(dst32 + (size_t)r * 1024 + col) = y * scale32;
                    u32x2 w; w.x = cvt_pk_bf16(y[0], y[1]); w.y = cvt_pk_bf16(y[2], y[3]);
                    *(u32x2*)(dst16 + (size_t)r * 1024 + col) = w; }
            }
        }
    }
}

__global__ void __launch_bounds__(NTHR, 2) fwd_megakernel(Args a_unused) {
    extern __shared__ __attribute__((aligned(16))) unsigned char lds_raw[];
    cg::grid_group grid = cg::this_grid();
    LAS unsigned char* lds = (LAS unsigned char*)lds_raw;
    const int G = gridDim.x, bid = blockIdx.x;

    for (int rep = 0; rep < REP_ELEM; ++rep) { const AP a = ld_args(); prep_layer(a, 0, (float*)lds_raw); prep_x(a); }
    grid.sync();
    unsigned bar_n = 0; unsigned* bar_ctr; { const AP a = ld_args(); bar_ctr = (unsigned*)(a->ws + OFF_BAR); }

#pragma unroll 1
    for (int layer = 0; layer < 2; ++layer) {
        { const AP a = ld_args(); unsigned char* ws = a->ws;
          PG1 p; p.K = 1024; p.lda = 1024; p.ldb = 1024; p.G = G; p.c = bid; p.A = (const bf16_t*)(ws + OFF_XB); p.Bt = (const bf16_t*)(ws + OFF_WIN);
          p.xa = (bf16_t*)(ws + OFF_R); p.ya = (bf16_t*)(ws + OFF_YA); p.sb = (bf16_t*)(ws + OFF_R + S17); p.sc = (bf16_t*)(ws + OFF_R + 2 * S17); p.sh = (bf16_t*)(ws + OFF_R + 3 * S17);
          p.apack = (bf16_t*)(ws + OFF_APACK); p.uss = (bf16_t*)(ws + OFF_USS); p.gl8 = ws + OFF_GL8;
          for (int rep = 0; rep < REP_GEMM; ++rep) gemm_phase(lds, p); }
        GSYNC();
        { const AP a = ld_args(); conv_phase(a, layer); }
        for (int rep = 0; rep < REP_ELEM; ++rep) { const AP a = ld_args(); ssm_s_gemm(a); }
        GSYNC();
        for (int rep = 0; rep < REP_ELEM; ++rep) { const AP a = ld_args(); ssm_carry(a, layer, (float*)lds_raw); }
        { const AP a = ld_args(); unsigned char* ws = a->ws;
          PGate p; p.K = 512; p.lda = 512; p.ldb = 512; p.G = G; p.c = bid; p.A = (const bf16_t*)(ws + OFF_XB); p.Bt = (const bf16_t*)(ws + OFF_WGATE);
          p.gxb = a->in[I_GXB] + layer * 512; p.gab = a->in[I_GAB] + layer * 512; p.lam = a->in[I_LAM] + layer * 512;
          p.aout = (float*)(ws + OFF_R + 2 * S17); p.bxout = (bf16_t*)(ws + OFF_R);
          for (int rep = 0; rep < REP_GEMM; ++rep) gemm_phase(lds, p); }
        GSYNC();
        { const AP a = ld_args(); unsigned char* ws = a->ws;
          PY p; p.K = 384; p.lda = 384; p.ldb = 384; p.G = G; p.c = bid; p.apack = (const bf16_t*)(ws + OFF_APACK); p.wyt = (const bf16_t*)(ws + OFF_WYT);
          p.dvec = a->in[I_SD] + layer * 512; p.zc = (bf16_t*)(ws + OFF_XB);
          for (int rep = 0; rep < REP_GEMM; ++rep) gemm_phase(lds, p); }
        for (int rep = 0; rep < REP_ELEM; ++rep) { const AP a = ld_args(); ssm_sample(a, layer, (G - 1 - bid) * 8 + (otid() >> 6), G * 8); }
        for (int rep = 0; rep < REP_ELEM; ++rep) { const AP a = ld_args(); lru_local(a); }
        GSYNC();
        { const AP a = ld_args(); unsigned char* ws = a->ws;
          PGlu p; p.K = 512; p.lda = 512; p.ldb = 512; p.G = G; p.c = bid; p.A = (const bf16_t*)(ws + OFF_XB); p.Bt = (const bf16_t*)(ws + OFF_WGLU);
          p.bias = a->in[I_GLB] + layer * 512; p.out = (bf16_t*)(ws + OFF_XB + S17);
          for (int rep = 0; rep < REP_GEMM; ++rep) gemm_phase(lds, p); }
        { const AP a = ld_args(); lru_apply(a, layer); }
        GSYNC();
        { const AP a = ld_args(); unsigned char* ws = a->ws;
          PMerge p; p.K = 512; p.lda = 512; p.ldb = 512; p.G = G; p.c = bid; p.a0 = (const bf16_t*)(ws + OFF_R);
          p.wp = (const bf16_t*)(ws + OFF_WP); p.gl8 = ws + OFF_GL8; p.mb = (bf16_t*)(ws + OFF_MB);
          for (int rep = 0; rep < REP_GEMM; ++rep) gemm_phase(lds, p); }
        GSYNC();
        { const AP a = ld_args(); unsigned char* ws = a->ws;
          PWout p; p.K = 1024; p.lda = 1024; p.ldb = 1024; p.G = G; p.c = bid; p.A = (const bf16_t*)(ws + OFF_MB); p.Bt = (const bf16_t*)(ws + OFF_WOUT);
          p.xp = layer == 0 ? a->in[I_XP] : a->out; p.xs = layer == 0 ? a->in[I_XS] : a->out + (size_t)MP * 1024; p.R = (float*)(ws + OFF_R); p.part = (float*)(ws + OFF_PW);
          gemm_phase(lds, p); }
        GSYNC();
        { const AP a = ld_args(); unsigned char* ws = a->ws;
          ln_phase((const float*)(ws + OFF_R), (float*)(ws + OFF_R), (bf16_t*)(ws + OFF_XB), a->in[I_L1G] + layer * 1024, a->in[I_L1B] + layer * 1024, ALPHA, (const float*)(ws + OFF_PW)); }
        GSYNC();
        { const AP a = ld_args(); unsigned char* ws = a->ws;
          PUp p; p.K = 1024; p.lda = 1024; p.ldb = 1024; p.G = G; p.c = bid; p.A = (const bf16_t*)(ws + OFF_XB); p.Bt = (const bf16_t*)(ws + OFF_WUP); p.h = (bf16_t*)(ws + OFF_H);
          for (int rep = 0; rep < REP_GEMM; ++rep) gemm_phase(lds, p); }
        GSYNC();
        { const AP a = ld_args(); unsigned char* ws = a->ws;
          PDown p; p.K = 4096; p.lda = 4096; p.ldb = 4096; p.G = G; p.c = bid; p.A = (const bf16_t*)(ws + OFF_H); p.Bt = (const bf16_t*)(ws + OFF_WDOWN); p.R = (float*)(ws + OFF_R); p.part = (float*)(ws + OFF_PD);
          gemm_phase(lds, p); }
        GSYNC();
        for (int rep = 0; rep < REP_ELEM; ++rep) { const AP a = ld_args(); unsigned char* ws = a->ws;
          ln_phase((const float*)(ws + OFF_R), a->out, (bf16_t*)(ws + OFF_XB), a->in[I_L2G] + layer * 1024, a->in[I_L2B] + layer * 1024, 1.0f, (const float*)(ws + OFF_PD)); }
        if (layer == 0) { __syncthreads(); for (int rep = 0; rep < REP_ELEM; ++rep) { const AP a = ld_args(); prep_layer(a, 1, (float*)lds_raw); } GSYNC(); }
    }
}

extern "C" void kernel_launch(void* const* d_in, const int* in_sizes, int n_in, void* d_out, int out_size, void* d_ws, size_t ws_size, hipStream_t stream) {
    constexpr size_t kDynLds = STAGE_BYTES;
    static int grid_blocks = 0;
    if (!grid_blocks) {
        int dev = 0, cus = 0, per_cu = 0;
        hipGetDevice(&dev);
        hipDeviceGetAttribute(&cus, hipDeviceAttributeMultiprocessorCount, dev);
        hipFuncSetAttribute((const void*)fwd_megakernel, hipFuncAttributeMaxDynamicSharedMemorySize, (int)kDynLds);
        hipOccupancyMaxActiveBlocksPerMultiprocessor(&per_cu, (const void*)fwd_megakernel, NTHR, kDynLds);
        if (per_cu < 1) per_cu = 1;
        grid_blocks = cus * per_cu;
        if (grid_blocks > 256) grid_blocks = 256;
        if (ws_size < WS_END || n_in != 36) fprintf(stderr, "kernel_launch: unexpected ws_size %zu (need %zu) or n_in %d\n", ws_size, (size_t)WS_END, n_in);
    }
    (void)hipMemsetAsync((char*)d_ws + OFF_BAR, 0, 256, stream);
    Args a{};
    for (int i = 0; i < 36; ++i) a.in[i] = (const float*)d_in[i];
    a.out = (float*)d_out; a.ws = (unsigned char*)d_ws;
    void* args[] = {&a};
    hipError_t e = hipLaunchCooperativeKernel((const void*)fwd_megakernel, dim3(grid_blocks), dim3(NTHR), args, kDynLds, stream);
    if (e != hipSuccess) fprintf(stderr, "cooperative launch failed: %s (grid %d)\n", hipGetErrorString(e), grid_blocks);
}
```

Baseline: 2.711 ms.

## Split sample-batch SSM/GLU/merge work onto dedicated blocks to overlap prompt phases

The sample (decode) rows are separated from the prompt rows in the GLU and merge GEMMs. Their tiles run on a few dedicated blocks earlier, overlapping with prompt-side phases, and ssm_sample moves earlier into the gate phase with its own output buffer. lru_apply is split into prompt and sample modes on disjoint block ranges. Thread id is now derived from a wave-uniform id plus mbcnt, and many per-phase REP/DRY macros are added for profiling. This trades more cross-phase dependency complexity for removing sample work from the critical path between global barriers.

```diff
diff --git a/kernel.hip b/kernel.hip
--- a/kernel.hip
+++ b/kernel.hip
@@ -3,9 +3,24 @@
 #include <cstdio>
 namespace cg = cooperative_groups;
 #define REP_GEMM 1
+#define REP_G1 REP_GEMM
+#define REP_GATE REP_GEMM
+#define REP_Y REP_GEMM
+#define REP_GLU REP_GEMM
+#define REP_MERGE REP_GEMM
+#define REP_UP REP_GEMM
 #define REP_ELEM 1
+#define REP_PREP REP_ELEM
+#define REP_SG REP_ELEM
+#define REP_CARRY REP_ELEM
+#define REP_SAMPLE REP_ELEM
+#define REP_LOCAL REP_ELEM
+#define REP_LN2 REP_ELEM
+#define DRY_CONV 0
+#define DRY_APPLY 0
+#define DRY_LN1 0
 #define REP_SYNC 1
-#define GSYNC() do { for (int _s = 0; _s < REP_SYNC; ++_s) { bar_n += (unsigned)G; gbar(bar_ctr, bar_n); } } while (0)
+#define GSYNC() do { for (int _s = 0; _s < REP_SYNC; ++_s) { bar_n += (unsigned)G; gbar(bar_ctr, bar_n, wv_); } } while (0)
 
 #define LAS __attribute__((address_space(3)))
 typedef unsigned short bf16_t;
@@ -45,7 +60,8 @@
 constexpr size_t OFF_PD = OFF_BAR + 256;
 constexpr size_t OFF_PW = OFF_GL8;
 constexpr size_t PART_STRIDE = (size_t)MS * 1024;
-constexpr size_t WS_END = OFF_PD + 3 * PART_STRIDE * 4;
+constexpr size_t OFF_ZCS = OFF_PD + 3 * PART_STRIDE * 4;
+constexpr size_t WS_END = OFF_ZCS + (size_t)MS * 512 * 2;
 static_assert(OFF_PD >= OFF_H + (size_t)M * 4096 * 2, "down partials must not overlap h");
 static_assert(WS_END <= (size_t)268435456, "workspace map exceeds 256 MiB");
 static_assert(OFF_MB + (size_t)M * 1024 * 2 <= OFF_USS, "m overlay");
@@ -87,12 +103,12 @@
 __device__ __forceinline__ u32x4 pack8(const f32x4 a, const f32x4 b) { u32x4 w; w.x = cvt_pk_bf16(a[0], a[1]); w.y = cvt_pk_bf16(a[2], a[3]); w.z = cvt_pk_bf16(b[0], b[1]); w.w = cvt_pk_bf16(b[2], b[3]); return w; }
 __device__ __forceinline__ void unpack8(const u32x4 w, float (&f)[8]) { f[0] = bflo(w.x); f[1] = bfhi(w.x); f[2] = bflo(w.y); f[3] = bfhi(w.y); f[4] = bflo(w.z); f[5] = bfhi(w.z); f[6] = bflo(w.w); f[7] = bfhi(w.w); }
 
-__device__ __forceinline__ int otid() { int t = threadIdx.x; asm volatile("" : "+v"(t)); return t; }
-
-__device__ __forceinline__ void gbar(unsigned* ctr, unsigned target) {
+__device__ __forceinline__ int otid(const int wv_) { int t = wv_ * 64 + (int)__builtin_amdgcn_mbcnt_hi(~0u, __builtin_amdgcn_mbcnt_lo(~0u, 0u)); asm volatile("" : "+v"(t)); return t; }
+
+__device__ __forceinline__ void gbar(unsigned* ctr, unsigned target, const int wv_) {
     asm volatile("s_waitcnt vmcnt(0)" ::: "memory");
     __syncthreads();
-    if (threadIdx.x == 0) {
+    if (otid(wv_) == 0) {
         __builtin_amdgcn_fence(__ATOMIC_RELEASE, "agent");
         asm volatile("s_waitcnt vmcnt(0)" ::: "memory");
         __hip_atomic_fetch_add(ctr, 1u, __ATOMIC_RELAXED, __HIP_MEMORY_SCOPE_AGENT);
@@ -116,8 +132,8 @@
 }
 
 template <class P>
-__device__ __forceinline__ void gemm_phase(LAS unsigned char* lds, const P& p) {
-    const int tid = otid(), wid = __builtin_amdgcn_readfirstlane(tid >> 6), lane = tid & 63, wr = wid >> 2, wc = wid & 3, fr = lane & 15, fq = lane >> 4;
+__device__ __forceinline__ void gemm_phase(LAS unsigned char* lds, const P& p, const int wv_) {
+    const int tid = otid(wv_), wid = __builtin_amdgcn_readfirstlane(tid >> 6), lane = tid & 63, wr = wid >> 2, wc = wid & 3, fr = lane & 15, fq = lane >> 4;
     unsigned voffA[2], voffB[2];
 #pragma unroll
     for (int i = 0; i < 2; ++i) { int R, C; stage_rc(tid * 16 + i * 8192, R, C); const int Rb = P::PERM ? ((R & ~31) + perm32(R & 31)) : R;
@@ -182,7 +198,9 @@
             PG8_STAGE(PG8_SB(1, 1), b3 + hB, voffB);
             PG8_WAIT_V(6); PG8_BAR; PG8_MMA(1, 1, At, B1); PG8_BAR;
         }
-        const bool rst = p.epi(acc, cur, wr, wc, fr, fq);
+        Unit eu = cur;
+        asm volatile("" : "+s"(eu.pm), "+s"(eu.pn), "+s"(eu.z));
+        const bool rst = p.epi(acc, eu, wr, wc, fr, fq);
         if (!has_next) break;
         if (rst) {
 #pragma unroll
@@ -328,12 +346,16 @@
 struct PGlu {
     __device__ __forceinline__ int nt(const Unit&) const { return K / BK; }
     static constexpr bool PERM = true;
-    int K, lda, ldb, G, c;
-    const bf16_t* A; const bf16_t* Bt; const float* bias; bf16_t* out;
-    __device__ __forceinline__ bool next(int i, Unit& u) const { const long L = (long)i * G + c; if (L >= 66 * 2) return false; tile_map((int)L, 66, 2, u.pm, u.pn); u.z = 0; return true; }
-    __device__ __forceinline__ const char* aptr(const Unit& u) const { return (const char*)A + (size_t)u.pm * 256 * 512 * 2; }
+    int K, lda, ldb, G, c, sample;
+    const bf16_t* A; const bf16_t* As; const bf16_t* Bt; const float* bias; bf16_t* out;
+    __device__ __forceinline__ bool next(int i, Unit& u) const {
+        if (sample) { const int j = c - 128; if (i != 0 || j < 0 || j >= 4) return false; u.pm = 64 + (j >> 1); u.pn = j & 1; u.z = 0; return true; }
+        const long L = (long)i * G + c; if (L >= 64 * 2) return false; tile_map((int)L, 64, 2, u.pm, u.pn); u.z = 0; return true; }
+    __device__ __forceinline__ const bf16_t* arow0(const Unit& u) const { return u.pm < 64 ? A + (size_t)u.pm * 256 * 512 : As + (size_t)(u.pm - 64) * 256 * 512; }
+    __device__ __forceinline__ const char* aptr(const Unit& u) const { return (const char*)arow0(u); }
     __device__ __forceinline__ const char* bptr(const Unit& u) const { return (const char*)Bt + (size_t)u.pn * 256 * 512 * 2; }
     __device__ __forceinline__ bool epi(Acc& acc, const Unit& u, int wr, int wc, int fr, int fq) const {
+        const bf16_t* zsrc = arow0(u);
 #pragma unroll
         for (int bj = 0; bj < 2; ++bj) {
             const int col = u.pn * 256 + bj * 128 + wc * 32 + 8 * fq;
@@ -341,8 +363,8 @@
 #pragma unroll
             for (int ai = 0; ai < 2; ++ai)
 #pragma unroll
-                for (int m = 0; m < 4; ++m) { const size_t r = (size_t)u.pm * 256 + ai * 128 + wr * 64 + m * 16 + fr;
-                    const u32x4 zw = *(const u32x4*)(A + r * 512 + col); float zf[8]; unpack8(zw, zf);
+                for (int m = 0; m < 4; ++m) { const int rl = ai * 128 + wr * 64 + m * 16 + fr; const size_t r = (size_t)u.pm * 256 + rl;
+                    const u32x4 zw = *(const u32x4*)(zsrc + (size_t)rl * 512 + col); float zf[8]; unpack8(zw, zf);
                     f32x4 y0, y1;
 #pragma unroll
                     for (int j = 0; j < 4; ++j) { y0[j] = zf[j] * sigm(acc[ai][bj][m][0][j] + b0[j]); y1[j] = zf[4 + j] * sigm(acc[ai][bj][m][1][j] + b1[j]); }
@@ -355,9 +377,11 @@
 struct PMerge {
     __device__ __forceinline__ int nt(const Unit&) const { return K / BK; }
     static constexpr bool PERM = true;
-    int K, lda, ldb, G, c;
+    int K, lda, ldb, G, c, sample;
     const bf16_t* a0; const bf16_t* wp; const unsigned char* gl8; bf16_t* mb;
-    __device__ __forceinline__ bool next(int i, Unit& u) const { const int ti = i / 3; const long L = (long)ti * G + c; if (L >= 66 * 4) return false; tile_map((int)L, 66, 4, u.pm, u.pn); u.z = i - ti * 3; return true; }
+    __device__ __forceinline__ bool next(int i, Unit& u) const { const int ti = i / 3;
+        if (sample) { const int j = c - (G - 8); if (ti != 0 || j < 0) return false; u.pm = 64 + (j >> 2); u.pn = j & 3; u.z = i; return true; }
+        const long L = (long)ti * G + c; if (L >= 64 * 4) return false; tile_map((int)L, 64, 4, u.pm, u.pn); u.z = i - ti * 3; return true; }
     __device__ __forceinline__ const char* aptr(const Unit& u) const { const size_t off = (u.z == 2) ? (OFF_XB + S17 - OFF_R) : (size_t)u.z * S17; return (const char*)a0 + off + (size_t)u.pm * 256 * 512 * 2; }
     __device__ __forceinline__ const char* bptr(const Unit& u) const { return (const char*)wp + ((size_t)u.z * 1024 + (size_t)u.pn * 256) * 512 * 2; }
     __device__ __forceinline__ bool epi(Acc& acc, const Unit& u, int wr, int wc, int fr, int fq) const {
@@ -468,8 +492,8 @@
     }
 };
 
-__device__ __forceinline__ void tconv_tile4(const float* W, bf16_t* Wt, int K, int N, int tk, int tn4, float* sm) {
-    const int tid = otid(), r = tid >> 3, c8 = (tid & 7) * 8;
+__device__ __forceinline__ void tconv_tile4(const float* W, bf16_t* Wt, int K, int N, int tk, int tn4, float* sm, const int wv_) {
+    const int tid = otid(wv_), r = tid >> 3, c8 = (tid & 7) * 8;
     const float* src = W + (size_t)(tk * 64 + r) * N + tn4 * 256 + c8;
     f32x4 v[4][2];
 #pragma unroll
@@ -502,7 +526,7 @@
     cr = (nr * ar + ni * ai) / den; ci = (ni * ar - nr * ai) / den;
 }
 
-__device__ __forceinline__ void prep_layer(AP a, int layer, float* sm) {
+__device__ __forceinline__ void prep_layer(AP a, int layer, float* sm, const int wv_) {
     unsigned char* ws = a->ws;
     const int G = gridDim.x;
     for (int t = blockIdx.x; t < 1072; t += G) {
@@ -513,9 +537,9 @@
         else if (t < 560) { tt = t - 496; W = a->in[I_WO] + (size_t)layer * 1024 * 1024; Wt = (bf16_t*)(ws + OFF_WOUT); K = 1024; N = 1024; }
         else if (t < 816) { tt = t - 560; W = a->in[I_UP] + (size_t)layer * 1024 * 4096; Wt = (bf16_t*)(ws + OFF_WUP); K = 1024; N = 4096; }
         else { tt = t - 816; W = a->in[I_DN] + (size_t)layer * 4096 * 1024; Wt = (bf16_t*)(ws + OFF_WDOWN); K = 4096; N = 1024; }
-        const int ntn = N / 256; tconv_tile4(W, Wt, K, N, tt / ntn, tt % ntn, sm);
-    }
-    const int gt = blockIdx.x * NTHR + otid(), GT = G * NTHR;
+        const int ntn = N / 256; tconv_tile4(W, Wt, K, N, tt / ntn, tt % ntn, sm, wv_);
+    }
+    const int gt = blockIdx.x * NTHR + otid(wv_), GT = G * NTHR;
     {
         bf16_t* wg = (bf16_t*)(ws + OFF_WGATE);
         for (int idx = gt; idx < 1024 * 64; idx += GT) {
@@ -576,9 +600,9 @@
     }
 }
 
-__device__ __forceinline__ void prep_x(AP a) {
+__device__ __forceinline__ void prep_x(AP a, const int wv_) {
     bf16_t* xb = (bf16_t*)(a->ws + OFF_XB);
-    const int gt = blockIdx.x * NTHR + otid(), GT = gridDim.x * NTHR;
+    const int gt = blockIdx.x * NTHR + otid(wv_), GT = gridDim.x * NTHR;
     for (int idx = gt; idx < M * 128; idx += GT) {
         const size_t e = (size_t)idx * 8; const float* src = e < (size_t)MP * 1024 ? a->in[I_XP] + e : a->in[I_XS] + (e - (size_t)MP * 1024);
         const f32x4 v0 = *(const f32x4*)src, v1 = *(const f32x4*)(src + 4);
@@ -586,13 +610,13 @@
     }
 }
 
-__device__ __forceinline__ void conv_phase(AP a, int layer) {
+__device__ __forceinline__ void conv_phase(AP a, int layer, bf16_t* bin_out, const int wv_) {
     unsigned char* ws = a->ws;
     const bf16_t* xa = (const bf16_t*)(ws + OFF_R); bf16_t* sb = (bf16_t*)(ws + OFF_R + S17);
     const bf16_t* sc = (const bf16_t*)(ws + OFF_R + 2 * S17); const bf16_t* sh = (const bf16_t*)(ws + OFF_R + 3 * S17);
     bf16_t* xac = (bf16_t*)(ws + OFF_XB);
     const float* caw = a->in[I_CAW] + layer * 4 * 512; const float* cab = a->in[I_CAB] + layer * 512; const float* cbw = a->in[I_CBW] + layer * 3 * 512;
-    const int gt = blockIdx.x * NTHR + otid(), GT = gridDim.x * NTHR;
+    const int gt = blockIdx.x * NTHR + otid(wv_), GT = gridDim.x * NTHR;
     for (int idx = gt; idx < (2048 + 128) * 64; idx += GT) {
         const int seg = idx >> 6, c0 = (idx & 63) * 8;
         const bool prompt = seg < 2048;
@@ -637,7 +661,7 @@
                     x0[j] = x1[j]; x1[j] = x2[j]; x2[j] = xv[j]; u1[j] = u2[j]; u2[j] = uu;
                 }
                 *(u32x4*)(xac + off) = pack8(o0, o1);
-                *(u32x4*)(sb + off) = pack8(q0, q1); }
+                *(u32x4*)(bin_out + off) = pack8(q0, q1); }
         }
         if (prompt) { if ((seg & 255) == 255) { const int b = seg >> 8;
                 float* o1 = a->out + O_LCP + ((size_t)(layer * 8 + b) * 3) * 512 + c0; float* o2 = a->out + O_SCP + ((size_t)(layer * 8 + b) * 2) * 512 + c0;
@@ -651,9 +675,9 @@
     }
 }
 
-__device__ __forceinline__ void ssm_s_gemm(AP a) {
+__device__ __forceinline__ void ssm_s_gemm(AP a, const int wv_) {
     const bf16_t* apack = (const bf16_t*)(a->ws + OFF_APACK); const bf16_t* w1 = (const bf16_t*)(a->ws + OFF_W1T); float* S = (float*)(a->ws + OFF_S);
-    const int tid_ = otid(); const int lane = tid_ & 63, wv = blockIdx.x * 8 + (tid_ >> 6), NW = gridDim.x * 8;
+    const int tid_ = otid(wv_); const int lane = tid_ & 63, wv = blockIdx.x * 8 + (tid_ >> 6), NW = gridDim.x * 8;
     const int lr = lane & 15, kq = lane >> 4;
     for (int t = wv; t < 1024; t += NW) {
         const int g = t >> 5, rt = (t >> 1) & 15, ct = t & 1;
@@ -683,9 +707,9 @@
     }
 }
 
-__device__ __forceinline__ void ssm_carry(AP a, int layer, float* sm) {
+__device__ __forceinline__ void ssm_carry(AP a, int layer, float* sm, const int wv_) {
     bf16_t* apack = (bf16_t*)(a->ws + OFF_APACK); const float* S = (const float*)(a->ws + OFF_S);
-    const int tid = otid(), p = tid & 63, seg = tid >> 6;
+    const int tid = otid(wv_), p = tid & 63, seg = tid >> 6;
     for (int pair = blockIdx.x; pair < 256; pair += gridDim.x) {
         const int b = pair >> 5, g = pair & 31, sp = g * 64 + p;
         float ar, ai, Ar, Ai;
@@ -711,12 +735,12 @@
     }
 }
 
-__device__ __forceinline__ void ssm_sample(AP a, int layer, int wv, int NW) {
-    const bf16_t* uss = (const bf16_t*)(a->ws + OFF_USS); bf16_t* zc = (bf16_t*)(a->ws + OFF_XB);
+__device__ __forceinline__ void ssm_sample(AP a, int layer, int wv, int NW, const int wv_) {
+    const bf16_t* uss = (const bf16_t*)(a->ws + OFF_USS); bf16_t* zc = (bf16_t*)(a->ws + OFF_ZCS);
     const float* are = a->in[I_SAR] + layer * 2048; const float* aim = a->in[I_SAI] + layer * 2048; const float* ldt = a->in[I_SDT] + layer * 2048;
     const float* bre = a->in[I_SBR] + layer * 32768; const float* bim = a->in[I_SBI] + layer * 32768;
     const float* cre = a->in[I_SCR] + layer * 32768; const float* cim = a->in[I_SCI] + layer * 32768; const float* dv = a->in[I_SD] + layer * 512;
-    const int lane = otid() & 63;
+    const int lane = otid(wv_) & 63;
     for (int t = wv; t < 128 * 32; t += NW) {
         const int b = t >> 5, g = t & 31, sp = g * 64 + lane;
         float ar, ai, cr, ci; abar_pow(are, aim, ldt, sp, 1.0f, ar, ai); ssm_coef(are, aim, ldt, sp, cr, ci);
@@ -742,15 +766,15 @@
 #pragma unroll
                 for (int o = 32; o >= 1; o >>= 1) y += __shfl_xor(y, o);
                 if (lane == c) { mine = y; ume = u[c]; } }
-            if (lane < 16) zc[(size_t)(MP + b * 4 + tt) * 512 + g * 16 + lane] = f2bf(gelu_t(mine + dme * ume));
+            if (lane < 16) zc[(size_t)(b * 4 + tt) * 512 + g * 16 + lane] = f2bf(gelu_t(mine + dme * ume));
         }
         a->out[O_SRS + (size_t)(layer * 128 + b) * 2048 + sp] = hr; a->out[O_SIS + (size_t)(layer * 128 + b) * 2048 + sp] = hi;
     }
 }
 
-__device__ __forceinline__ void lru_local(AP a) {
+__device__ __forceinline__ void lru_local(AP a, const int wv_) {
     const float* av = (const float*)(a->ws + OFF_R + 2 * S17); const bf16_t* bx = (const bf16_t*)(a->ws + OFF_R); f32x2* car = (f32x2*)(a->ws + OFF_CAR);
-    const int gt = blockIdx.x * NTHR + otid(), GT = gridDim.x * NTHR;
+    const int gt = blockIdx.x * NTHR + otid(wv_), GT = gridDim.x * NTHR;
     for (int idx = gt; idx < 8 * 32 * 512; idx += GT) {
         const int c = idx & 511, sc = idx >> 9;
         const size_t base = (size_t)sc * 64 * 512 + c;
@@ -766,7 +790,7 @@
     }
 }
 template <int B>
-__device__ __forceinline__ float lru_run(const float* av, bf16_t* bx, const bf16_t* ya, size_t base, int n, float h) {
+__device__ __forceinline__ float lru_run(const float* av, const bf16_t* bx, bf16_t* ao, const bf16_t* ya, size_t base, int n, float h) {
     for (int t0 = 0; t0 < n; t0 += B) {
         float aa[B]; bf16_t bb[B], yy[B];
 #pragma unroll
@@ -775,16 +799,18 @@
 #pragma unroll
         for (int j = 0; j < B; ++j) { h = aa[j] * h + bf2f(bb[j]); oo[j] = f2bf(h * gelu_t(bf2f(yy[j]))); }
 #pragma unroll
-        for (int j = 0; j < B; ++j) bx[base + (size_t)(t0 + j) * 512] = oo[j];
+        for (int j = 0; j < B; ++j) ao[base + (size_t)(t0 + j) * 512] = oo[j];
     }
     return h;
 }
-__device__ __forceinline__ void lru_apply(AP a, int layer) {
-    const float* av = (const float*)(a->ws + OFF_R + 2 * S17); bf16_t* bx = (bf16_t*)(a->ws + OFF_R); const f32x2* car = (const f32x2*)(a->ws + OFF_CAR);
+__device__ __forceinline__ void lru_apply(AP a, int layer, bf16_t* ao, int mode, const int wv_) {
+    const float* av = (const float*)(a->ws + OFF_R + 2 * S17); const bf16_t* bx = (const bf16_t*)(a->ws + OFF_R); const f32x2* car = (const f32x2*)(a->ws + OFF_CAR);
     const bf16_t* ya = (const bf16_t*)(a->ws + OFF_YA);
-    const int gt = blockIdx.x * NTHR + otid(), GT = gridDim.x * NTHR;
-    for (int idx = gt; idx < 8 * 32 * 512 + 128 * 512; idx += GT) {
-        if (idx < 8 * 32 * 512) {
+    const int G = gridDim.x, bid = blockIdx.x;
+    if (mode == 0) {
+        if (bid >= G - 8) return;
+        const int GP = G - 8; int v = bid - 128; if (v < 0) v += GP;
+        for (int idx = v * NTHR + otid(wv_); idx < 8 * 32 * 512; idx += GP * NTHR) {
             const int c = idx & 511, sc = idx >> 9, seq = sc >> 5, chunk = sc & 31;
             float h = 0.f;
             f32x2 ph[31];
@@ -792,19 +818,21 @@
             for (int k = 0; k < 31; ++k) ph[k] = car[(seq * 32 + (k < chunk ? k : 0)) * 512 + c];
 #pragma unroll
             for (int k = 0; k < 31; ++k) if (k < chunk) h = ph[k].x * h + ph[k].y;
-            h = lru_run<8>(av, bx, ya, (size_t)sc * 64 * 512 + c, 64, h);
+            h = lru_run<8>(av, bx, ao, ya, (size_t)sc * 64 * 512 + c, 64, h);
             if (chunk == 31) a->out[O_LHP + (size_t)(layer * 8 + seq) * 512 + c] = h;
-        } else {
-            const int j = idx - 8 * 32 * 512, c = j & 511, b = j >> 9;
+        }
+    } else {
+        for (int j = bid * NTHR + otid(wv_); j < 128 * 512; j += G * NTHR) {
+            const int c = j & 511, b = j >> 9;
             float h = a->in[I_SLH][(size_t)(layer * 128 + b) * 512 + c];
-            h = lru_run<4>(av, bx, ya, (size_t)(MP + b * 4) * 512 + c, 4, h);
+            h = lru_run<4>(av, bx, ao, ya, (size_t)(MP + b * 4) * 512 + c, 4, h);
             a->out[O_LHS + (size_t)(layer * 128 + b) * 512 + c] = h;
         }
     }
 }
 
-__device__ __forceinline__ void ln_phase(const float* src, float* dst32, bf16_t* dst16, const float* gam, const float* bet, const float scale32, const float* part) {
-    const int tid_ = otid(); const int lane = tid_ & 63, wv = blockIdx.x * 8 + (tid_ >> 6), NW = gridDim.x * 8;
+__device__ __forceinline__ void ln_phase(const float* src, float* dst32, bf16_t* dst16, const float* gam, const float* bet, const float scale32, const float* part, const int wv_) {
+    const int tid_ = otid(wv_); const int lane = tid_ & 63, wv = blockIdx.x * 8 + (tid_ >> 6), NW = gridDim.x * 8;
     for (int r0 = wv; r0 < M; r0 += 3 * NW) {
         f32x4 v[3][4];
 #pragma unroll
@@ -846,8 +874,9 @@
     cg::grid_group grid = cg::this_grid();
     LAS unsigned char* lds = (LAS unsigned char*)lds_raw;
     const int G = gridDim.x, bid = blockIdx.x;
-
-    for (int rep = 0; rep < REP_ELEM; ++rep) { const AP a = ld_args(); prep_layer(a, 0, (float*)lds_raw); prep_x(a); }
+    const int wv_ = __builtin_amdgcn_readfirstlane((int)threadIdx.x >> 6);
+
+    for (int rep = 0; rep < REP_PREP; ++rep) { const AP a = ld_args(); prep_layer(a, 0, (float*)lds_raw, wv_); prep_x(a, wv_); }
     grid.sync();
     unsigned bar_n = 0; unsigned* bar_ctr; { const AP a = ld_args(); bar_ctr = (unsigned*)(a->ws + OFF_BAR); }
 
@@ -857,55 +886,68 @@
           PG1 p; p.K = 1024; p.lda = 1024; p.ldb = 1024; p.G = G; p.c = bid; p.A = (const bf16_t*)(ws + OFF_XB); p.Bt = (const bf16_t*)(ws + OFF_WIN);
           p.xa = (bf16_t*)(ws + OFF_R); p.ya = (bf16_t*)(ws + OFF_YA); p.sb = (bf16_t*)(ws + OFF_R + S17); p.sc = (bf16_t*)(ws + OFF_R + 2 * S17); p.sh = (bf16_t*)(ws + OFF_R + 3 * S17);
           p.apack = (bf16_t*)(ws + OFF_APACK); p.uss = (bf16_t*)(ws + OFF_USS); p.gl8 = ws + OFF_GL8;
-          for (int rep = 0; rep < REP_GEMM; ++rep) gemm_phase(lds, p); }
+          for (int rep = 0; rep < REP_G1; ++rep) gemm_phase(lds, p, wv_); }
         GSYNC();
-        { const AP a = ld_args(); conv_phase(a, layer); }
-        for (int rep = 0; rep < REP_ELEM; ++rep) { const AP a = ld_args(); ssm_s_gemm(a); }
+        if (DRY_CONV) { const AP a = ld_args(); conv_phase(a, layer, (bf16_t*)(a->ws + OFF_XB + S17), wv_); }
+        { const AP a = ld_args(); conv_phase(a, layer, (bf16_t*)(a->ws + OFF_R + S17), wv_); }
+        for (int rep = 0; rep < REP_SG; ++rep) { const AP a = ld_args(); ssm_s_gemm(a, wv_); }
         GSYNC();
-        for (int rep = 0; rep < REP_ELEM; ++rep) { const AP a = ld_args(); ssm_carry(a, layer, (float*)lds_raw); }
+        for (int rep = 0; rep < REP_CARRY; ++rep) { const AP a = ld_args(); ssm_carry(a, layer, (float*)lds_raw, wv_); }
         { const AP a = ld_args(); unsigned char* ws = a->ws;
           PGate p; p.K = 512; p.lda = 512; p.ldb = 512; p.G = G; p.c = bid; p.A = (const bf16_t*)(ws + OFF_XB); p.Bt = (const bf16_t*)(ws + OFF_WGATE);
           p.gxb = a->in[I_GXB] + layer * 512; p.gab = a->in[I_GAB] + layer * 512; p.lam = a->in[I_LAM] + layer * 512;
           p.aout = (float*)(ws + OFF_R + 2 * S17); p.bxout = (bf16_t*)(ws + OFF_R);
-          for (int rep = 0; rep < REP_GEMM; ++rep) gemm_phase(lds, p); }
+          for (int rep = 0; rep < REP_GATE; ++rep) gemm_phase(lds, p, wv_); }
+        for (int rep = 0; rep < REP_SAMPLE; ++rep) if (bid >= 8) { const AP a = ld_args(); ssm_sample(a, layer, (bid - 8) * 8 + wv_, (G - 8) * 8, wv_); }
         GSYNC();
         { const AP a = ld_args(); unsigned char* ws = a->ws;
           PY p; p.K = 384; p.lda = 384; p.ldb = 384; p.G = G; p.c = bid; p.apack = (const bf16_t*)(ws + OFF_APACK); p.wyt = (const bf16_t*)(ws + OFF_WYT);
           p.dvec = a->in[I_SD] + layer * 512; p.zc = (bf16_t*)(ws + OFF_XB);
-          for (int rep = 0; rep < REP_GEMM; ++rep) gemm_phase(lds, p); }
-        for (int rep = 0; rep < REP_ELEM; ++rep) { const AP a = ld_args(); ssm_sample(a, layer, (G - 1 - bid) * 8 + (otid() >> 6), G * 8); }
-        for (int rep = 0; rep < REP_ELEM; ++rep) { const AP a = ld_args(); lru_local(a); }
+          for (int rep = 0; rep < REP_Y; ++rep) gemm_phase(lds, p, wv_); }
+        { const AP a = ld_args(); unsigned char* ws = a->ws;
+          PGlu p; p.K = 512; p.lda = 512; p.ldb = 512; p.G = G; p.c = bid; p.sample = 1; p.A = (const bf16_t*)(ws + OFF_XB); p.As = (const bf16_t*)(ws + OFF_ZCS); p.Bt = (const bf16_t*)(ws + OFF_WGLU);
+          p.bias = a->in[I_GLB] + layer * 512; p.out = (bf16_t*)(ws + OFF_XB + S17);
+          gemm_phase(lds, p, wv_); }
+        { const AP a = ld_args(); lru_apply(a, layer, (bf16_t*)(a->ws + OFF_R), 1, wv_); }
+        for (int rep = 0; rep < REP_LOCAL; ++rep) { const AP a = ld_args(); lru_local(a, wv_); }
         GSYNC();
         { const AP a = ld_args(); unsigned char* ws = a->ws;
-          PGlu p; p.K = 512; p.lda = 512; p.ldb = 512; p.G = G; p.c = bid; p.A = (const bf16_t*)(ws + OFF_XB); p.Bt = (const bf16_t*)(ws + OFF_WGLU);
+          PGlu p; p.K = 512; p.lda = 512; p.ldb = 512; p.G = G; p.c = bid; p.sample = 0; p.A = (const bf16_t*)(ws + OFF_XB); p.As = (const bf16_t*)(ws + OFF_ZCS); p.Bt = (const bf16_t*)(ws + OFF_WGLU);
           p.bias = a->in[I_GLB] + layer * 512; p.out = (bf16_t*)(ws + OFF_XB + S17);
-          for (int rep = 0; rep < REP_GEMM; ++rep) gemm_phase(lds, p); }
-        { const AP a = ld_args(); lru_apply(a, layer); }
+          for (int rep = 0; rep < REP_GLU; ++rep) gemm_phase(lds, p, wv_); }
+        { const AP a = ld_args(); unsigned char* ws = a->ws;
+          PMerge p; p.K = 512; p.lda = 512; p.ldb = 512; p.G = G; p.c = bid; p.sample = 1; p.a0 = (const bf16_t*)(ws + OFF_R);
+          p.wp = (const bf16_t*)(ws + OFF_WP); p.gl8 = ws + OFF_GL8; p.mb = (bf16_t*)(ws + OFF_MB);
+          gemm_phase(lds, p, wv_); }
+        if (DRY_APPLY) { const AP a = ld_args(); lru_apply(a, layer, (bf16_t*)(a->ws + OFF_S), 0, wv_); }
+        { const AP a = ld_args(); lru_apply(a, layer, (bf16_t*)(a->ws + OFF_R), 0, wv_); }
         GSYNC();
         { const AP a = ld_args(); unsigned char* ws = a->ws;
-          PMerge p; p.K = 512; p.lda = 512; p.ldb = 512; p.G = G; p.c = bid; p.a0 = (const bf16_t*)(ws + OFF_R);
+          PMerge p; p.K = 512; p.lda = 512; p.ldb = 512; p.G = G; p.c = bid; p.sample = 0; p.a0 = (const bf16_t*)(ws + OFF_R);
           p.wp = (const bf16_t*)(ws + OFF_WP); p.gl8 = ws + OFF_GL8; p.mb = (bf16_t*)(ws + OFF_MB);
-          for (int rep = 0; rep < REP_GEMM; ++rep) gemm_phase(lds, p); }
+          for (int rep = 0; rep < REP_MERGE; ++rep) gemm_phase(lds, p, wv_); }
         GSYNC();
         { const AP a = ld_args(); unsigned char* ws = a->ws;
           PWout p; p.K = 1024; p.lda = 1024; p.ldb = 1024; p.G = G; p.c = bid; p.A = (const bf16_t*)(ws + OFF_MB); p.Bt = (const bf16_t*)(ws + OFF_WOUT);
           p.xp = layer == 0 ? a->in[I_XP] : a->out; p.xs = layer == 0 ? a->in[I_XS] : a->out + (size_t)MP * 1024; p.R = (float*)(ws + OFF_R); p.part = (float*)(ws + OFF_PW);
-          gemm_phase(lds, p); }
+          gemm_phase(lds, p, wv_); }
         GSYNC();
-        { const AP a = ld_args(); unsigned char* ws = a->ws;
-          ln_phase((const float*)(ws + OFF_R), (float*)(ws + OFF_R), (bf16_t*)(ws + OFF_XB), a->in[I_L1G] + layer * 1024, a->in[I_L1B] + layer * 1024, ALPHA, (const float*)(ws + OFF_PW)); }
+        if (DRY_LN1) { const AP a = ld_args(); unsigned char* ws = a->ws;
+          ln_phase((const float*)(ws + OFF_R), a->out, (bf16_t*)(ws + OFF_XB), a->in[I_L1G] + layer * 1024, a->in[I_L1B] + layer * 1024, ALPHA, (const float*)(ws + OFF_PW), wv_); }
+        { const AP a = ld_args(); unsigned char* ws = a->ws;
+          ln_phase((const float*)(ws + OFF_R), (float*)(ws + OFF_R), (bf16_t*)(ws + OFF_XB), a->in[I_L1G] + layer * 1024, a->in[I_L1B] + layer * 1024, ALPHA, (const float*)(ws + OFF_PW), wv_); }
         GSYNC();
         { const AP a = ld_args(); unsigned char* ws = a->ws;
           PUp p; p.K = 1024; p.lda = 1024; p.ldb = 1024; p.G = G; p.c = bid; p.A = (const bf16_t*)(ws + OFF_XB); p.Bt = (const bf16_t*)(ws + OFF_WUP); p.h = (bf16_t*)(ws + OFF_H);
-          for (int rep = 0; rep < REP_GEMM; ++rep) gemm_phase(lds, p); }
+          for (int rep = 0; rep < REP_UP; ++rep) gemm_phase(lds, p, wv_); }
         GSYNC();
         { const AP a = ld_args(); unsigned char* ws = a->ws;
           PDown p; p.K = 4096; p.lda = 4096; p.ldb = 4096; p.G = G; p.c = bid; p.A = (const bf16_t*)(ws + OFF_H); p.Bt = (const bf16_t*)(ws + OFF_WDOWN); p.R = (float*)(ws + OFF_R); p.part = (float*)(ws + OFF_PD);
-          gemm_phase(lds, p); }
+          gemm_phase(lds, p, wv_); }
         GSYNC();
-        for (int rep = 0; rep < REP_ELEM; ++rep) { const AP a = ld_args(); unsigned char* ws = a->ws;
-          ln_phase((const float*)(ws + OFF_R), a->out, (bf16_t*)(ws + OFF_XB), a->in[I_L2G] + layer * 1024, a->in[I_L2B] + layer * 1024, 1.0f, (const float*)(ws + OFF_PD)); }
-        if (layer == 0) { __syncthreads(); for (int rep = 0; rep < REP_ELEM; ++rep) { const AP a = ld_args(); prep_layer(a, 1, (float*)lds_raw); } GSYNC(); }
+        for (int rep = 0; rep < REP_LN2; ++rep) { const AP a = ld_args(); unsigned char* ws = a->ws;
+          ln_phase((const float*)(ws + OFF_R), a->out, (bf16_t*)(ws + OFF_XB), a->in[I_L2G] + layer * 1024, a->in[I_L2B] + layer * 1024, 1.0f, (const float*)(ws + OFF_PD), wv_); }
+        if (layer == 0) { __syncthreads(); for (int rep = 0; rep < REP_PREP; ++rep) { const AP a = ld_args(); prep_layer(a, 1, (float*)lds_raw, wv_); } GSYNC(); }
     }
 }
 
```

Result: faster. 2.575 ms (-5.0%).
